# Kernel optimization log

Measured on AMD Instinct MI355X. Metric: run time of the kernel, lower is better.

## Reference

```python
"""One inference step of a hybrid diffusion / flow-matching backbone (DEPTH layers).

Each layer: adaLN-modulated pre-RMSNorm -> four parallel token mixers fed by ONE combined
input projection (A: windowed GQA with sink logits, B: bidirectional RG-LRU, C: bidirectional
gated DeltaNet, D: full GQA with 2-D axial rotary) -> per-branch projection to D_MODEL,
per-channel sigmoid-gated merge, one output projection -> gated residual -> adaLN-modulated
pre-RMSNorm -> squared-ReLU MLP -> gated residual.
Context tokens are an un-noised prefix sharing the same weights, modulated by c_ctx and
reading only context; latent tokens read all context plus latent tokens.

Inputs:
  x_prompt  (BATCH, SEQ, D_MODEL)          context tokens of new requests (group i)
  x_sample  (DEC_BATCH, DEC_SEQ, D_MODEL)  noisy latent grid tokens (group ii)
  c         (DEC_BATCH, D_MODEL)           conditioning vectors for group ii
  cache_a_k, cache_a_v (DEC_BATCH, DEPTH, PAST_LEN, A_HKV, HEAD_DIM)  mixer A context keys/values
  cache_d_k, cache_d_v (DEC_BATCH, DEPTH, PAST_LEN, D_HKV, HEAD_DIM)  mixer D context keys/values
  state_lru (DEC_BATCH, DEPTH, 2, LRU_W)                       final context RG-LRU state [fwd, bwd]
  state_gdn (DEC_BATCH, DEPTH, 2, GDN_H, GDN_DK, GDN_DV)       final context DeltaNet state [fwd, bwd]
  c_ctx     (D_MODEL,)                     learned context modulation vector
  then per-layer weights stacked on a leading DEPTH axis.
Output tuple:
  (y_prompt (BATCH, SEQ, D_MODEL), y_sample (DEC_BATCH, DEC_SEQ, D_MODEL),
   new_a_k, new_a_v (BATCH, DEPTH, SEQ, A_HKV, HEAD_DIM),
   new_d_k, new_d_v (BATCH, DEPTH, SEQ, D_HKV, HEAD_DIM),
   new_lru (BATCH, DEPTH, 2, LRU_W), new_gdn (BATCH, DEPTH, 2, GDN_H, GDN_DK, GDN_DV))
"""
import numpy as np
import jax
import jax.numpy as jnp
from jax import lax

D_MODEL = 1024
BATCH = 32
SEQ = 256
DEPTH = 2
DEC_BATCH = 2
DEC_SEQ = 4096
PAST_LEN = 512

GRID_W = 64
HEAD_DIM = 64
N_BRANCH = 4
BRANCH_W = D_MODEL // N_BRANCH
A_HQ = BRANCH_W // HEAD_DIM
A_HKV = A_HQ // 2
WINDOW = 128
Q_BLOCK = 128
LRU_W = BRANCH_W
LRU_BLOCKS = 4
LRU_BW = LRU_W // LRU_BLOCKS
LRU_C = 8.0
CONV_W = 4
CONV_LEFT = CONV_W // 2
GDN_H = 4
GDN_DK = BRANCH_W // GDN_H
GDN_DV = BRANCH_W // GDN_H
CHUNK = 64
D_HQ = BRANCH_W // HEAD_DIM
D_HKV = D_HQ // 2
D_FF = 4 * D_MODEL
ROPE_BASE = 10000.0
EPS = 1e-6
NEG = -1e30
IN_WIDTHS = (A_HQ * HEAD_DIM, A_HKV * HEAD_DIM, A_HKV * HEAD_DIM,
             LRU_W, LRU_W,
             GDN_H * GDN_DK, GDN_H * GDN_DK, GDN_H * GDN_DV, GDN_H * GDN_DV, 2 * GDN_H, 2 * GDN_H,
             D_HQ * HEAD_DIM, D_HKV * HEAD_DIM, D_HKV * HEAD_DIM)
IN_COLS = sum(IN_WIDTHS)


def split_points():
    return tuple(int(s) for s in np.cumsum(IN_WIDTHS)[:-1])


def rms_norm(x, g):
    xf = x.astype(jnp.float32)
    y = xf * lax.rsqrt(jnp.mean(xf * xf, axis=-1, keepdims=True) + EPS)
    return (y * g.astype(jnp.float32)).astype(x.dtype)


def l2_normalize(x):
    return x * lax.rsqrt(jnp.sum(x * x, axis=-1, keepdims=True) + EPS)


def modulate(x, g, shift, scale):
    return rms_norm(x, g) * (1 + scale[:, None, :]) + shift[:, None, :]


def centred_dwconv(x, w):
    T = x.shape[1]
    xp = jnp.pad(x, ((0, 0), (CONV_LEFT, CONV_W - 1 - CONV_LEFT), (0, 0)))
    return sum(xp[:, j:j + T] * w[j] for j in range(CONV_W))


def axial_rope(T):
    rows = T // GRID_W
    row = jnp.repeat(jnp.arange(rows, dtype=jnp.float32), GRID_W)
    col = jnp.tile(jnp.arange(GRID_W, dtype=jnp.float32), rows)
    n_freq = HEAD_DIM // 4
    inv = ROPE_BASE ** (-jnp.arange(n_freq, dtype=jnp.float32) / n_freq)
    ang = jnp.stack([row[:, None] * inv, col[:, None] * inv], axis=1)
    return jnp.cos(ang), jnp.sin(ang)


def apply_rope(x, cos, sin):
    T = x.shape[1]
    shp = (T,) + (1,) * (x.ndim - 3) + cos.shape[1:]
    c = cos.reshape(shp)
    s = sin.reshape(shp)
    xr = x.astype(jnp.float32).reshape(x.shape[:-1] + (2, 2, HEAD_DIM // 4))
    x1 = xr[..., 0, :]
    x2 = xr[..., 1, :]
    out = jnp.stack([x1 * c - x2 * s, x2 * c + x1 * s], axis=-2)
    return out.reshape(x.shape).astype(x.dtype)


def sink_softmax(s, sink):
    if sink is None:
        return jax.nn.softmax(s, axis=-1)
    sk = sink.astype(jnp.float32)[:, :, None, None]
    m = jnp.maximum(jnp.max(s, axis=-1, keepdims=True), sk)
    e = jnp.exp(s - m)
    return e / (jnp.sum(e, axis=-1, keepdims=True) + jnp.exp(sk - m))


def attn_heads(q, k, v, qg, kg, hq, hkv):
    B, T, _ = q.shape
    q = rms_norm(q.reshape(B, T, hkv, hq // hkv, HEAD_DIM), qg)
    k = rms_norm(k.reshape(B, T, hkv, HEAD_DIM), kg)
    return q, k, v.reshape(B, T, hkv, HEAD_DIM)


def blocked_attention(q, k, v, sink):
    B, T, HKV, G, _ = q.shape
    nb = T // Q_BLOCK
    qb = jnp.moveaxis(q.reshape(B, nb, Q_BLOCK, HKV, G, HEAD_DIM), 1, 0)
    scale = HEAD_DIM ** -0.5

    def one_block(qi):
        s = jnp.einsum("bqhgd,bkhd->bhgqk", qi, k).astype(jnp.float32) * scale
        p = sink_softmax(s, sink).astype(v.dtype)
        return jnp.einsum("bhgqk,bkhd->bqhgd", p, v)

    o = lax.map(one_block, qb)
    return jnp.moveaxis(o, 0, 1).reshape(B, T, HKV * G * HEAD_DIM)


def banded_attention(q, k, v, ck, cv, sink):
    B, T, HKV, G, _ = q.shape
    nb = T // WINDOW
    qb = q.reshape(B, nb, WINDOW, HKV, G, HEAD_DIM)

    def band(t):
        tp = jnp.pad(t, ((0, 0), (WINDOW, WINDOW), (0, 0), (0, 0))).reshape(B, nb + 2, WINDOW, HKV, HEAD_DIM)
        return jnp.concatenate([tp[:, :-2], tp[:, 1:-1], tp[:, 2:]], axis=2)

    kb, vb = band(k), band(v)
    qpos = jnp.arange(nb)[:, None] * WINDOW + jnp.arange(WINDOW)[None]
    kpos = jnp.arange(nb)[:, None] * WINDOW - WINDOW + jnp.arange(3 * WINDOW)[None]
    valid = ((kpos >= 0) & (kpos < T))[:, None, :]
    mask = valid & (jnp.abs(qpos[:, :, None] - kpos[:, None, :]) <= WINDOW)
    scale = HEAD_DIM ** -0.5
    s_loc = jnp.einsum("bnqhgd,bnkhd->bnhgqk", qb, kb).astype(jnp.float32) * scale
    s_loc = jnp.where(mask[None, :, None, None], s_loc, NEG)
    s_ctx = jnp.einsum("bnqhgd,bkhd->bnhgqk", qb, ck).astype(jnp.float32) * scale
    p = sink_softmax(jnp.concatenate([s_ctx, s_loc], axis=-1), sink).astype(v.dtype)
    C = ck.shape[1]
    o = (jnp.einsum("bnhgqk,bkhd->bnqhgd", p[..., :C], cv)
         + jnp.einsum("bnhgqk,bnkhd->bnqhgd", p[..., C:], vb))
    return o.reshape(B, T, HKV * G * HEAD_DIM)


def rglru_direction(x, wr, br, wi, bi, lam, h0):
    B, T, _ = x.shape
    xb = x.reshape(B, T, LRU_BLOCKS, LRU_BW)
    r = jax.nn.sigmoid(jnp.einsum("btnc,ncd->btnd", xb, wr).reshape(B, T, LRU_W) + br)
    i = jax.nn.sigmoid(jnp.einsum("btnc,ncd->btnd", xb, wi).reshape(B, T, LRU_W) + bi)
    log_a = -LRU_C * r * jax.nn.softplus(-lam.astype(jnp.float32))
    a = jnp.exp(log_a)
    b = jnp.sqrt(-jnp.expm1(2.0 * log_a)) * (i * x)
    a_cum, h = lax.associative_scan(lambda e1, e2: (e1[0] * e2[0], e2[0] * e1[1] + e2[1]), (a, b), axis=1)
    h = h + a_cum * h0.astype(jnp.float32)[:, None, :]
    return h, h[:, -1]


def rglru_mixer(xr, gate, lp, st0):
    x = (centred_dwconv(xr, lp["lru_conv_w"]) + lp["lru_conv_b"]).astype(jnp.float32)
    hf, sf = rglru_direction(x, lp["lru_wr"][0], lp["lru_br"][0], lp["lru_wi"][0], lp["lru_bi"][0],
                             lp["lru_lam"][0], st0[:, 0])
    hb, sb = rglru_direction(jnp.flip(x, 1), lp["lru_wr"][1], lp["lru_br"][1], lp["lru_wi"][1],
                             lp["lru_bi"][1], lp["lru_lam"][1], st0[:, 1])
    y = (hf + jnp.flip(hb, 1)) * jax.nn.gelu(gate.astype(jnp.float32))
    return y.astype(xr.dtype), jnp.stack([sf, sb], axis=1)


def gdn_chunked(q, k, v, g, beta, s0):
    B, T, H, DK = q.shape
    DV = v.shape[-1]
    N = T // CHUNK

    def chunks(t):
        return jnp.moveaxis(t.reshape((B, N, CHUNK, H) + t.shape[3:]), 3, 1)

    q, k, v, g, beta = chunks(q), chunks(k), chunks(v), chunks(g), chunks(beta)
    gc = jnp.cumsum(g, axis=-1)
    idx = jnp.arange(CHUNK)
    incl = idx[:, None] >= idx[None, :]
    strict = idx[:, None] > idx[None, :]
    decay = jnp.exp(jnp.where(incl, gc[..., :, None] - gc[..., None, :], -jnp.inf))
    kk = jnp.einsum("bhnid,bhnjd->bhnij", k, k)
    lower = jnp.eye(CHUNK, dtype=jnp.float32) + jnp.where(strict, beta[..., None] * kk * decay, 0.0)
    rhs = jnp.concatenate([v * beta[..., None], k * (beta * jnp.exp(gc))[..., None]], axis=-1)
    sol = lax.linalg.triangular_solve(lower, rhs, left_side=True, lower=True)
    u, w = sol[..., :DV], sol[..., DV:]
    qk = jnp.einsum("bhnid,bhnjd->bhnij", q, k) * decay

    def step(S, xs):
        q_i, k_i, u_i, w_i, qk_i, gc_i = xs
        v_new = u_i - jnp.einsum("bhck,bhkv->bhcv", w_i, S)
        o = (jnp.einsum("bhck,bhkv->bhcv", q_i * jnp.exp(gc_i)[..., None], S)
             + jnp.einsum("bhij,bhjv->bhiv", qk_i, v_new))
        g_last = gc_i[..., -1:]
        S = (S * jnp.exp(g_last)[..., None]
             + jnp.einsum("bhck,bhcv->bhkv", k_i * jnp.exp(g_last - gc_i)[..., None], v_new))
        return S, o

    xs = tuple(jnp.moveaxis(t, 2, 0) for t in (q, k, u, w, qk, gc))
    S, o = lax.scan(step, s0.astype(jnp.float32), xs)
    o = jnp.moveaxis(jnp.moveaxis(o, 0, 2), 1, 3).reshape(B, T, H, DV)
    return o, S


def gdn_mixer(q, k, v, z, a, bb, lp, s0):
    B, T, _ = q.shape
    qkv = jax.nn.silu(centred_dwconv(jnp.concatenate([q, k, v], axis=-1), lp["gdn_conv_w"]).astype(jnp.float32))
    q, k, v = jnp.split(qkv, (GDN_H * GDN_DK, 2 * GDN_H * GDN_DK), axis=-1)
    q = l2_normalize(q.reshape(B, T, GDN_H, GDN_DK)) * (GDN_DK ** -0.5)
    k = l2_normalize(k.reshape(B, T, GDN_H, GDN_DK))
    v = v.reshape(B, T, GDN_H, GDN_DV)
    a = a.astype(jnp.float32).reshape(B, T, 2, GDN_H)
    g = -jnp.exp(lp["gdn_a_log"].astype(jnp.float32)) * jax.nn.softplus(a + lp["gdn_dt_bias"])
    beta = jax.nn.sigmoid(bb.astype(jnp.float32).reshape(B, T, 2, GDN_H))
    of, sf = gdn_chunked(q, k, v, g[:, :, 0], beta[:, :, 0], s0[:, 0])
    fl = lambda t: jnp.flip(t, 1)
    ob, sb = gdn_chunked(fl(q), fl(k), fl(v), fl(g[:, :, 1]), fl(beta[:, :, 1]), s0[:, 1])
    o = rms_norm(of + fl(ob), lp["gdn_norm_g"]) * jax.nn.silu(z.astype(jnp.float32).reshape(B, T, GDN_H, GDN_DV))
    return o.reshape(B, T, BRANCH_W).astype(z.dtype), jnp.stack([sf, sb], axis=1)


def token_mixing(h, lp, ctx, rope):
    B, T, _ = h.shape
    (aq, ak, av, lx, lg, gq, gk, gv, gz, ga, gb, dq, dk, dv) = jnp.split(h @ lp["w_in"], split_points(), axis=-1)
    aq, ak, av = attn_heads(aq, ak, av, lp["a_qn_g"], lp["a_kn_g"], A_HQ, A_HKV)
    dq, dk, dv = attn_heads(dq, dk, dv, lp["d_qn_g"], lp["d_kn_g"], D_HQ, D_HKV)
    sink = lp["a_sink"].reshape(A_HKV, A_HQ // A_HKV)
    if ctx is None:
        o_a = blocked_attention(aq, ak, av, sink)
        o_d = blocked_attention(dq, dk, dv, None)
        lru0 = jnp.zeros((B, 2, LRU_W), jnp.float32)
        gdn0 = jnp.zeros((B, 2, GDN_H, GDN_DK, GDN_DV), jnp.float32)
    else:
        cak, cav, cdk, cdv, lru0, gdn0 = ctx
        cos, sin = rope
        o_a = banded_attention(apply_rope(aq, cos, sin), apply_rope(ak, cos, sin), av, cak, cav, sink)
        o_d = blocked_attention(apply_rope(dq, cos, sin),
                                jnp.concatenate([cdk, apply_rope(dk, cos, sin)], axis=1),
                                jnp.concatenate([cdv, dv], axis=1), None)
    o_b, lru_s = rglru_mixer(lx, lg, lp, lru0)
    o_c, gdn_s = gdn_mixer(gq, gk, gv, gz, ga, gb, lp, gdn0)
    branches = jnp.stack([o_a, o_b, o_c, o_d], axis=2)
    proj = jnp.einsum("btmc,mcd->btmd", branches, lp["w_branch"])
    gates = jax.nn.sigmoid((h @ lp["w_merge"] + lp["b_merge"]).reshape(B, T, N_BRANCH, D_MODEL))
    y = jnp.sum(gates * proj, axis=2) @ lp["w_out"]
    return y, (ak, av, dk, dv, lru_s.astype(h.dtype), gdn_s.astype(h.dtype))


def trunk_layer(x, cond, lp, ctx, rope):
    mod = jax.nn.silu(cond) @ lp["mod_w"] + lp["mod_b"]
    sh1, sc1, g1, sh2, sc2, g2 = jnp.split(mod, 6, axis=-1)
    y, new_ctx = token_mixing(modulate(x, lp["norm1_g"], sh1, sc1), lp, ctx, rope)
    x = x + g1[:, None, :] * y
    h = modulate(x, lp["norm2_g"], sh2, sc2)
    x = x + g2[:, None, :] * (jnp.square(jax.nn.relu(h @ lp["mlp_w1"])) @ lp["mlp_w2"])
    return x, new_ctx


def setup_inputs(seed: int = 0) -> dict:
    key = jax.random.key(seed)
    ks = iter(jax.random.split(key, 64))
    nrm = lambda shape, s=1.0: jax.random.normal(next(ks), shape, jnp.float32) * s
    gain = lambda shape: 1.0 + nrm(shape, 0.05)
    u = jax.random.uniform(next(ks), (DEPTH, 2, LRU_W), jnp.float32, 0.9, 0.999)
    dt = jnp.exp(jax.random.uniform(next(ks), (DEPTH, 2, GDN_H), jnp.float32, np.log(1e-3), np.log(1e-1)))
    return {
        "x_prompt": nrm((BATCH, SEQ, D_MODEL)),
        "x_sample": nrm((DEC_BATCH, DEC_SEQ, D_MODEL)),
        "c": nrm((DEC_BATCH, D_MODEL)),
        "cache_a_k": nrm((DEC_BATCH, DEPTH, PAST_LEN, A_HKV, HEAD_DIM)),
        "cache_a_v": nrm((DEC_BATCH, DEPTH, PAST_LEN, A_HKV, HEAD_DIM)),
        "cache_d_k": nrm((DEC_BATCH, DEPTH, PAST_LEN, D_HKV, HEAD_DIM)),
        "cache_d_v": nrm((DEC_BATCH, DEPTH, PAST_LEN, D_HKV, HEAD_DIM)),
        "state_lru": nrm((DEC_BATCH, DEPTH, 2, LRU_W), 0.5),
        "state_gdn": nrm((DEC_BATCH, DEPTH, 2, GDN_H, GDN_DK, GDN_DV), 0.3),
        "c_ctx": nrm((D_MODEL,)),
        "mod_w": nrm((DEPTH, D_MODEL, 6 * D_MODEL), 0.5 * D_MODEL ** -0.5),
        "mod_b": nrm((DEPTH, 6 * D_MODEL), 0.01),
        "norm1_g": gain((DEPTH, D_MODEL)),
        "norm2_g": gain((DEPTH, D_MODEL)),
        "w_in": nrm((DEPTH, D_MODEL, IN_COLS), D_MODEL ** -0.5),
        "a_qn_g": gain((DEPTH, HEAD_DIM)),
        "a_kn_g": gain((DEPTH, HEAD_DIM)),
        "a_sink": nrm((DEPTH, A_HQ)),
        "lru_conv_w": nrm((DEPTH, CONV_W, LRU_W), CONV_W ** -0.5),
        "lru_conv_b": nrm((DEPTH, LRU_W), 0.01),
        "lru_wr": nrm((DEPTH, 2, LRU_BLOCKS, LRU_BW, LRU_BW), LRU_BW ** -0.5),
        "lru_br": nrm((DEPTH, 2, LRU_W), 0.01),
        "lru_wi": nrm((DEPTH, 2, LRU_BLOCKS, LRU_BW, LRU_BW), LRU_BW ** -0.5),
        "lru_bi": nrm((DEPTH, 2, LRU_W), 0.01),
        "lru_lam": jnp.log(u) - jnp.log1p(-u),
        "gdn_conv_w": nrm((DEPTH, CONV_W, 2 * GDN_H * GDN_DK + GDN_H * GDN_DV), CONV_W ** -0.5),
        "gdn_a_log": jnp.log(jax.random.uniform(next(ks), (DEPTH, 2, GDN_H), jnp.float32, 1.0, 16.0)),
        "gdn_dt_bias": dt + jnp.log(-jnp.expm1(-dt)),
        "gdn_norm_g": gain((DEPTH, GDN_DV)),
        "d_qn_g": gain((DEPTH, HEAD_DIM)),
        "d_kn_g": gain((DEPTH, HEAD_DIM)),
        "w_branch": nrm((DEPTH, N_BRANCH, BRANCH_W, D_MODEL), BRANCH_W ** -0.5),
        "w_merge": nrm((DEPTH, D_MODEL, N_BRANCH * D_MODEL), D_MODEL ** -0.5),
        "b_merge": nrm((DEPTH, N_BRANCH * D_MODEL), 0.01),
        "w_out": nrm((DEPTH, D_MODEL, D_MODEL), D_MODEL ** -0.5),
        "mlp_w1": nrm((DEPTH, D_MODEL, D_FF), D_MODEL ** -0.5),
        "mlp_w2": nrm((DEPTH, D_FF, D_MODEL), D_FF ** -0.5),
    }


def reference(x_prompt, x_sample, c, cache_a_k, cache_a_v, cache_d_k, cache_d_v, state_lru, state_gdn,
              c_ctx, mod_w, mod_b, norm1_g, norm2_g, w_in, a_qn_g, a_kn_g, a_sink, lru_conv_w, lru_conv_b,
              lru_wr, lru_br, lru_wi, lru_bi, lru_lam, gdn_conv_w, gdn_a_log, gdn_dt_bias, gdn_norm_g,
              d_qn_g, d_kn_g, w_branch, w_merge, b_merge, w_out, mlp_w1, mlp_w2):
    def layer_params(l):
        return dict(mod_w=mod_w[l], mod_b=mod_b[l], norm1_g=norm1_g[l], norm2_g=norm2_g[l], w_in=w_in[l],
                    a_qn_g=a_qn_g[l], a_kn_g=a_kn_g[l], a_sink=a_sink[l], lru_conv_w=lru_conv_w[l],
                    lru_conv_b=lru_conv_b[l], lru_wr=lru_wr[l], lru_br=lru_br[l], lru_wi=lru_wi[l],
                    lru_bi=lru_bi[l], lru_lam=lru_lam[l], gdn_conv_w=gdn_conv_w[l], gdn_a_log=gdn_a_log[l],
                    gdn_dt_bias=gdn_dt_bias[l], gdn_norm_g=gdn_norm_g[l], d_qn_g=d_qn_g[l], d_kn_g=d_kn_g[l],
                    w_branch=w_branch[l], w_merge=w_merge[l], b_merge=b_merge[l], w_out=w_out[l],
                    mlp_w1=mlp_w1[l], mlp_w2=mlp_w2[l])

    xp = x_prompt
    ctx_tensors = []
    for l in range(DEPTH):
        xp, ctx_l = trunk_layer(xp, c_ctx[None, :], layer_params(l), None, None)
        ctx_tensors.append(ctx_l)
    new_a_k, new_a_v, new_d_k, new_d_v, new_lru, new_gdn = [jnp.stack(t, axis=1) for t in zip(*ctx_tensors)]

    rope = axial_rope(x_sample.shape[1])
    xs = x_sample
    for l in range(DEPTH):
        ctx_l = (cache_a_k[:, l], cache_a_v[:, l], cache_d_k[:, l], cache_d_v[:, l], state_lru[:, l], state_gdn[:, l])
        xs, _ = trunk_layer(xs, c, layer_params(l), ctx_l, rope)

    return (xp, xs, new_a_k, new_a_v, new_d_k, new_d_v, new_lru, new_gdn)
```

## Files before the change

kernel.hip:

```cpp
#include <hip/hip_runtime.h>
#include <hip/hip_cooperative_groups.h>
#include <cstdio>
namespace cg = cooperative_groups;

#ifndef MULTI_LAUNCH
#define MULTI_LAUNCH 0
#endif
#ifndef PHM
#define PHM 0xFFFFFFFFu
#endif
#define PHON(b) ((PHM >> (b)) & 1u)
#ifndef DUPM
#define DUPM 0u
#endif
#define NREP(b) (1 + ((DUPM >> (b)) & 1u))

typedef unsigned short u16;
using bf16x8 = __attribute__((ext_vector_type(8))) short;
using f32x4 = __attribute__((ext_vector_type(4))) float;
using u32x4 = __attribute__((ext_vector_type(4))) unsigned;
#define DI __device__ __forceinline__
#define MFMA16(a, b, c) __builtin_amdgcn_mfma_f32_16x16x32_bf16((a), (b), (c), 0, 0, 0)

constexpr int NTOK = 16384;
constexpr int DM = 1024;
constexpr int LDI = 2592;
constexpr int C_AQ = 0, C_AK = 256, C_AV = 384, C_LX = 512, C_LG = 768, C_GQ = 1024, C_GK = 1280, C_GV = 1536, C_GZ = 1792,
              C_DQ = 2048, C_DK = 2304, C_DV = 2432, C_GA = 2560, C_GB = 2568;
constexpr int NIN_PAD = 2688;

constexpr size_t WS_MOD = 0;
constexpr size_t WS_CTR = WS_MOD + 2 * 3 * 6144 * 4;
constexpr size_t WS_BAR = WS_CTR + 256;
constexpr size_t WS_LRUC = WS_BAR + 3456 * 4 + 256;
constexpr size_t WS_KC = WS_LRUC + (size_t)512 * 2 * 2 * 256 * 4;
constexpr size_t WS_GVEC = WS_KC + (size_t)16 * 512 * 64 * 2;
constexpr size_t WS_LRUW = WS_GVEC + (size_t)1024 * 2 * 256 * 4;
constexpr size_t WS_WIN = WS_LRUW + (size_t)256 * 64 * 16;
constexpr size_t WS_WM = WS_WIN + (size_t)NIN_PAD * 1024 * 2;
constexpr size_t WS_WB = WS_WM + (size_t)4096 * 1024 * 2;
constexpr size_t WS_WO = WS_WB + (size_t)4 * 1024 * 256 * 2;
constexpr size_t WS_W1 = WS_WO + (size_t)1024 * 1024 * 2;
constexpr size_t WS_W2 = WS_W1 + (size_t)4096 * 1024 * 2;
constexpr size_t WS_H = WS_W2 + (size_t)1024 * 4096 * 2;
constexpr size_t WS_BIG = WS_H + (size_t)NTOK * 1024 * 2;
constexpr size_t WS_INPROJ = WS_BIG;
constexpr size_t WS_BRANCH = WS_INPROJ + (size_t)NTOK * LDI * 2;
constexpr size_t WS_QHAT = WS_BRANCH + (size_t)NTOK * 1024 * 2;
constexpr size_t WS_KT = WS_QHAT + (size_t)1024 * 4096 * 2;
constexpr size_t WS_UW = WS_KT + (size_t)1024 * 4096 * 2;
constexpr size_t WS_QK = WS_UW + (size_t)1024 * 2 * 8192 * 2;
constexpr size_t WS_END = WS_QK + (size_t)1024 * 2 * 4096 * 2;
constexpr size_t WS_HIDDEN = WS_BIG;
constexpr size_t WS_MERGED = WS_BIG;
static_assert(WS_HIDDEN + (size_t)NTOK * 4096 * 2 <= WS_END, "hidden must fit");
static_assert(WS_END <= (size_t)256 * 1024 * 1024, "workspace budget");

constexpr size_t O_X = 0, O_AK = 16777216, O_AV = 18874368, O_DK = 20971520, O_DV = 23068672, O_LRU = 25165824, O_GDN = 25198592;

struct Params {
  const float* in[37];
  float* out;
  unsigned char* ws;
};

typedef const Params __attribute__((address_space(4)))* KP;
constexpr int SMEM_BYTES = 65536;
constexpr int DYN_LDS = SMEM_BYTES + 64;

DI int ltid() { int t = threadIdx.x; asm volatile("" : "+v"(t)); return t; }
typedef __bf16 bf16v2 __attribute__((ext_vector_type(2)));
DI u16 f2bf(float x) { __bf16 h = (__bf16)x; return __builtin_bit_cast(u16, h); }
DI float bf2f(u16 h) { return __uint_as_float(((unsigned)h) << 16); }
DI unsigned pack2(float a, float b) { bf16v2 v = {(__bf16)a, (__bf16)b}; return __builtin_bit_cast(unsigned, v); }
DI float bflo(unsigned u) { return __uint_as_float(u << 16); }
DI float bfhi(unsigned u) { return __uint_as_float(u & 0xffff0000u); }
DI float sigm(float x) { return 1.f / (1.f + __expf(-x)); }
DI float siluf_(float x) { return x / (1.f + __expf(-x)); }
DI float softplusf_(float x) { return x > 20.f ? x : log1pf(__expf(x)); }
DI float gelu_tanh(float x) { float u = 0.7978845608028654f * (x + 0.044715f * x * x * x); float t = 1.f - 2.f / (__expf(2.f * u) + 1.f); return 0.5f * x * (1.f + t); }
DI float wave_sum(float v) {
#pragma unroll
  for (int o = 32; o > 0; o >>= 1) v += __shfl_xor(v, o, 64);
  return v;
}
DI u32x4 mku4(unsigned a, unsigned b, unsigned c, unsigned d) { u32x4 v = {a, b, c, d}; return v; }
DI bf16x8 mk8(unsigned a, unsigned b, unsigned c, unsigned d) { u32x4 v = {a, b, c, d}; return __builtin_bit_cast(bf16x8, v); }
DI bf16x8 pack8(const f32x4& x, const f32x4& y) { return mk8(pack2(x[0], x[1]), pack2(x[2], x[3]), pack2(y[0], y[1]), pack2(y[2], y[3])); }
DI bf16x8 ld8(const u16* p) { return *(const bf16x8*)p; }
DI bf16x8 ldperm(const u16* p) { uint2 a = *(const uint2*)p; uint2 b = *(const uint2*)(p + 16); return mk8(a.x, a.y, b.x, b.y); }
DI int mod_group(int row) { return row < 8192 ? 0 : 1 + ((row - 8192) >> 12); }
DI const float* x_in_row(KP p, int l, int row) {
  if (l == 0) return row < 8192 ? p->in[0] + (size_t)row * DM : p->in[1] + (size_t)(row - 8192) * DM;
  return p->out + (size_t)row * DM;
}
DI unsigned swap16(unsigned u) { return (u >> 16) | (u << 16); }
DI u32x4 rev8(u32x4 v) { return mku4(swap16(v.w), swap16(v.z), swap16(v.y), swap16(v.x)); }

DI void mod_item(KP p, int item, unsigned char* smem) {
  float* sc = (float*)smem;
  float* sr = sc + 3072;
  const int tid = ltid();
  const int l = item / 96, cb = item % 96;
  for (int i = tid; i < 3072; i += 256) {
    int g = i >> 10, k = i & 1023;
    float c = g == 0 ? p->in[9][k] : p->in[2][(g - 1) * 1024 + k];
    sc[i] = siluf_(c);
  }
  __syncthreads();
  const int col = cb * 64 + (tid & 63), kg = tid >> 6;
  const float* W = p->in[10] + (size_t)l * 1024 * 6144;
  float a0 = 0.f, a1 = 0.f, a2 = 0.f;
  for (int k = kg * 256; k < kg * 256 + 256; ++k) {
    float w = W[(size_t)k * 6144 + col];
    a0 += sc[k] * w; a1 += sc[1024 + k] * w; a2 += sc[2048 + k] * w;
  }
  sr[(kg * 3 + 0) * 64 + (tid & 63)] = a0; sr[(kg * 3 + 1) * 64 + (tid & 63)] = a1; sr[(kg * 3 + 2) * 64 + (tid & 63)] = a2;
  __syncthreads();
  if (tid < 192) {
    int g = tid >> 6, cc = tid & 63;
    float s = p->in[11][l * 6144 + cb * 64 + cc];
    for (int q = 0; q < 4; ++q) s += sr[(q * 3 + g) * 64 + cc];
    ((float*)(p->ws + WS_MOD))[(l * 3 + g) * 6144 + cb * 64 + cc] = s;
  }
  __syncthreads();
}

DI void conv_tile(const float* src, int N, int k0, int n0, u16* dst, int K, bool perm, unsigned char* smem) {
  float* tile = (float*)smem;
  const int tid = ltid();
#pragma unroll
  for (int i = 0; i < 4; ++i) {
    int kr = (tid >> 4) + 16 * i, nc = (tid & 15) * 4;
    float4 v = make_float4(0.f, 0.f, 0.f, 0.f);
    if (n0 + nc < N) v = *(const float4*)(src + (size_t)(k0 + kr) * N + n0 + nc);
    tile[kr * 65 + nc] = v.x; tile[kr * 65 + nc + 1] = v.y; tile[kr * 65 + nc + 2] = v.z; tile[kr * 65 + nc + 3] = v.w;
  }
  __syncthreads();
#pragma unroll
  for (int i = 0; i < 2; ++i) {
    int n = (tid >> 3) + 32 * i, k8 = (tid & 7) * 8;
    int ng = n0 + n;
    if (ng < N) {
      int row = ng;
      if (perm) row = ng < 2048 ? ng : (ng < 2064 ? 2560 + (ng - 2048) : ng - 16);
      u32x4 o;
      o.x = pack2(tile[(k8 + 0) * 65 + n], tile[(k8 + 1) * 65 + n]);
      o.y = pack2(tile[(k8 + 2) * 65 + n], tile[(k8 + 3) * 65 + n]);
      o.z = pack2(tile[(k8 + 4) * 65 + n], tile[(k8 + 5) * 65 + n]);
      o.w = pack2(tile[(k8 + 6) * 65 + n], tile[(k8 + 7) * 65 + n]);
      *(u32x4*)(dst + (size_t)row * K + k0 + k8) = o;
    }
  }
  __syncthreads();
}

constexpr int CONV_ITEMS = 4241;
DI void convert_item(KP p, int l, int item, unsigned char* smem) {
  unsigned char* ws = p->ws;
  if (item < 656) { int kt = item / 41, nt = item % 41; conv_tile(p->in[14] + (size_t)l * 1024 * 2576, 2576, kt * 64, nt * 64, (u16*)(ws + WS_WIN), 1024, true, smem); return; }
  item -= 656;
  if (item < 1024) { int kt = item >> 6, nt = item & 63; conv_tile(p->in[32] + (size_t)l * 1024 * 4096, 4096, kt * 64, nt * 64, (u16*)(ws + WS_WM), 1024, false, smem); return; }
  item -= 1024;
  if (item < 256) { int m = item >> 6, r = item & 63, kt = r >> 4, nt = r & 15;
    conv_tile(p->in[31] + ((size_t)l * 4 + m) * 256 * 1024, 1024, kt * 64, nt * 64, (u16*)(ws + WS_WB) + (size_t)m * 1024 * 256, 256, false, smem); return; }
  item -= 256;
  if (item < 256) { int kt = item >> 4, nt = item & 15; conv_tile(p->in[34] + (size_t)l * 1024 * 1024, 1024, kt * 64, nt * 64, (u16*)(ws + WS_WO), 1024, false, smem); return; }
  item -= 256;
  if (item < 1024) { int kt = item >> 6, nt = item & 63; conv_tile(p->in[35] + (size_t)l * 1024 * 4096, 4096, kt * 64, nt * 64, (u16*)(ws + WS_W1), 1024, false, smem); return; }
  item -= 1024;
  if (item < 1024) { int kt = item >> 4, nt = item & 15; conv_tile(p->in[36] + (size_t)l * 4096 * 1024, 1024, kt * 64, nt * 64, (u16*)(ws + WS_W2), 4096, false, smem); return; }
  u32x4* z = (u32x4*)((u16*)(ws + WS_WIN) + (size_t)2576 * 1024);
  for (int i = ltid(); i < 112 * 1024 / 8; i += 256) z[i] = mku4(0, 0, 0, 0);
}

DI void lruw_item(KP p, int item) {
  const int gid = item * 256 + ltid();
  const int lane = gid & 63, fg = gid >> 6;
  const int s2 = fg & 1, j = (fg >> 1) & 3, n = (fg >> 3) & 3, g = (fg >> 5) & 1, ld_ = fg >> 6;
  const int lq = lane & 15, quad = lane >> 4;
  const float* W = (g == 0 ? p->in[20] : p->in[22]) + ((size_t)(ld_ * 4 + n) * 64) * 64 + (size_t)(s2 * 32 + quad * 8) * 64 + j * 16 + lq;
  u32x4 o = {pack2(W[0], W[64]), pack2(W[128], W[192]), pack2(W[256], W[320]), pack2(W[384], W[448])};
  ((u32x4*)(p->ws + WS_LRUW))[gid] = o;
}

template <int which>
DI void norm_item(KP p, int l, int item) {
  const int lane = ltid() & 63, wave = ltid() >> 6;
  const int row = item * 4 + wave;
  const float* x = x_in_row(p, which == 0 ? l : 2, row);
  const float* g = p->in[which == 0 ? 12 : 13] + l * 1024;
  const float* mod = (const float*)(p->ws + WS_MOD) + (l * 3 + mod_group(row)) * 6144;
  const float* sh = mod + (which == 0 ? 0 : 3072);
  const float* sc = mod + (which == 0 ? 1024 : 4096);
  f32x4 v[4]; float ss = 0.f;
#pragma unroll
  for (int i = 0; i < 4; ++i) { v[i] = *(const f32x4*)(x + i * 256 + lane * 4); ss += v[i].x * v[i].x + v[i].y * v[i].y + v[i].z * v[i].z + v[i].w * v[i].w; }
  ss = wave_sum(ss);
  const float rstd = rsqrtf(ss * (1.f / 1024.f) + 1e-6f);
  u16* H = (u16*)(p->ws + WS_H) + (size_t)row * 1024;
#pragma unroll
  for (int i = 0; i < 4; ++i) {
    int c = i * 256 + lane * 4;
    float4 gg = *(const float4*)(g + c), s1 = *(const float4*)(sc + c), s0 = *(const float4*)(sh + c);
    float y0 = v[i].x * rstd * gg.x * (1.f + s1.x) + s0.x, y1 = v[i].y * rstd * gg.y * (1.f + s1.y) + s0.y;
    float y2 = v[i].z * rstd * gg.z * (1.f + s1.z) + s0.z, y3 = v[i].w * rstd * gg.w * (1.f + s1.w) + s0.w;
    *(uint2*)(H + c) = make_uint2(pack2(y0, y1), pack2(y2, y3));
  }
}

DI int lds_byte(int r, int c) {
  int st = (r >> 4) * 2 + (c >> 5), ob = (r & 15) * 64 + (c & 31) * 2;
  return st * 1024 + (ob ^ (((ob >> 9) & 1) << 5));
}
DI void stage_rc(int b, int& R, int& C) {
  int st = b >> 10, sb = b & 1023, swz = sb ^ (((sb >> 9) & 1) << 5);
  R = (st >> 1) * 16 + (swz >> 6);
  C = (st & 1) * 32 + ((swz & 63) >> 1);
}
template <int MT, int NT, bool pre = false>
DI void gemm_acc(f32x4 (&acc)[MT][NT], const u16* __restrict__ A, int lda, const u16* __restrict__ Bt, int ldb, int K, unsigned char* smem,
                 const u16* nxtA = nullptr, int nlda = 0, const u16* nxtB = nullptr, int nldb = 0) {
  constexpr int TA = MT * 32 * 128, TB = NT * 32 * 128, STAGE = TA + TB;
  static_assert(2 * STAGE <= 65536, "LDS");
  const int tid = ltid(), lane = tid & 63, wid = tid >> 6, wm = wid >> 1, wn = wid & 1;
  const int fr = lane & 15, fq = lane >> 4;
  const u16* ga[MT]; const u16* gb[NT];
#pragma unroll
  for (int i = 0; i < MT; ++i) { int R, C; stage_rc(wid * 1024 + i * 4096 + lane * 16, R, C); ga[i] = A + (size_t)R * lda + C; }
#pragma unroll
  for (int i = 0; i < NT; ++i) { int R, C; stage_rc(wid * 1024 + i * 4096 + lane * 16, R, C); gb[i] = Bt + (size_t)R * ldb + C; }
#define GLDS_STAGE(buf, k0)                                                                                                        \
  do {                                                                                                                             \
    _Pragma("unroll") for (int i = 0; i < MT; ++i)                                                                                 \
      __builtin_amdgcn_global_load_lds((const unsigned*)(ga[i] + (k0)), (unsigned*)(smem + (buf) * STAGE + wid * 1024 + i * 4096), 16, 0, 0); \
    _Pragma("unroll") for (int i = 0; i < NT; ++i)                                                                                 \
      __builtin_amdgcn_global_load_lds((const unsigned*)(gb[i] + (k0)), (unsigned*)(smem + (buf) * STAGE + TA + wid * 1024 + i * 4096), 16, 0, 0); \
  } while (0)
  if (!pre) {
    __syncthreads();
    GLDS_STAGE(0, 0);
  }
  asm volatile("s_waitcnt vmcnt(0)" ::: "memory");
  __syncthreads();
  const int nt = K >> 6;
  for (int t = 0; t < nt; ++t) {
    const int cur = t & 1;
    if (t + 1 < nt) GLDS_STAGE(cur ^ 1, (t + 1) * 64);
    const unsigned char* sA = smem + cur * STAGE;
    const unsigned char* sB = sA + TA;
#pragma unroll
    for (int s = 0; s < 2; ++s) {
      bf16x8 bfr[NT];
#pragma unroll
      for (int j = 0; j < NT; ++j) bfr[j] = *(const bf16x8*)(sB + lds_byte(wn * NT * 16 + j * 16 + fr, s * 32 + fq * 8));
#pragma unroll
      for (int i = 0; i < MT; ++i) {
        bf16x8 af = *(const bf16x8*)(sA + lds_byte(wm * MT * 16 + i * 16 + fr, s * 32 + fq * 8));
#pragma unroll
        for (int j = 0; j < NT; ++j) acc[i][j] = MFMA16(af, bfr[j], acc[i][j]);
      }
    }
    asm volatile("s_waitcnt vmcnt(0)" ::: "memory");
    __syncthreads();
  }
  if (nxtA) {
#pragma unroll
    for (int i = 0; i < MT; ++i) { int R, C; stage_rc(wid * 1024 + i * 4096 + lane * 16, R, C);
      __builtin_amdgcn_global_load_lds((const unsigned*)(nxtA + (unsigned)(R * nlda + C)), (unsigned*)(smem + wid * 1024 + i * 4096), 16, 0, 0); }
#pragma unroll
    for (int i = 0; i < NT; ++i) { int R, C; stage_rc(wid * 1024 + i * 4096 + lane * 16, R, C);
      __builtin_amdgcn_global_load_lds((const unsigned*)(nxtB + (unsigned)(R * nldb + C)), (unsigned*)(smem + TA + wid * 1024 + i * 4096), 16, 0, 0); }
  }
#undef GLDS_STAGE
}

template <int MT, int NT>
DI void gemm_prefetch(const u16* A, int lda, const u16* Bt, int ldb, unsigned char* smem) {
  constexpr int TA = MT * 32 * 128;
  const int tid = ltid(), lane = tid & 63, wid = tid >> 6;
  __syncthreads();
#pragma unroll
  for (int i = 0; i < MT; ++i) { int R, C; stage_rc(wid * 1024 + i * 4096 + lane * 16, R, C);
    __builtin_amdgcn_global_load_lds((const unsigned*)(A + (unsigned)(R * lda + C)), (unsigned*)(smem + wid * 1024 + i * 4096), 16, 0, 0); }
#pragma unroll
  for (int i = 0; i < NT; ++i) { int R, C; stage_rc(wid * 1024 + i * 4096 + lane * 16, R, C);
    __builtin_amdgcn_global_load_lds((const unsigned*)(Bt + (unsigned)(R * ldb + C)), (unsigned*)(smem + TA + wid * 1024 + i * 4096), 16, 0, 0); }
}

template <int MT, int NT> DI void zero_acc(f32x4 (&acc)[MT][NT]) {
#pragma unroll
  for (int i = 0; i < MT; ++i)
#pragma unroll
    for (int j = 0; j < NT; ++j) acc[i][j] = f32x4{0.f, 0.f, 0.f, 0.f};
}

#define EPI_LOOP(MT, NT)                                                          \
  const int tid_ = ltid(), lane_ = tid_ & 63, wave_ = tid_ >> 6;                   \
  const int wm_ = wave_ >> 1, wn_ = wave_ & 1, lq_ = lane_ & 15, quad_ = lane_ >> 4; \
  _Pragma("unroll") for (int i = 0; i < MT; ++i)                                   \
  _Pragma("unroll") for (int j = 0; j < NT; ++j)                                   \
  _Pragma("unroll") for (int r = 0; r < 4; ++r)
#define EPI_ROW(m0, MT) ((m0) + wm_ * (MT) * 16 + i * 16 + quad_ * 4 + r)
#define EPI_COL(n0, NT) ((n0) + wn_ * (NT) * 16 + j * 16 + lq_)

constexpr int GMT = 4;
DI void inproj_item(KP p, int mt, int nt, unsigned char* smem) {
  const int m0 = mt * (GMT * 32), n0 = nt * 128;
  f32x4 acc[GMT][4]; zero_acc<GMT, 4>(acc);
  gemm_acc<GMT, 4>(acc, (const u16*)(p->ws + WS_H) + (size_t)m0 * 1024, 1024, (const u16*)(p->ws + WS_WIN) + (size_t)n0 * 1024, 1024, 1024, smem);
  u16* C = (u16*)(p->ws + WS_INPROJ);
  EPI_LOOP(GMT, 4) { int row = EPI_ROW(m0, GMT), col = EPI_COL(n0, 4); if (col < LDI) C[(size_t)row * LDI + col] = f2bf(acc[i][j][r]); }
}

DI void merge_item(KP p, int l, int mt, int nt, unsigned char* smem) {
  const int m0 = mt * 128, n0 = nt * 128;
  const u16* H = (const u16*)(p->ws + WS_H) + (size_t)m0 * 1024;
  const u16* BR = (const u16*)(p->ws + WS_BRANCH) + (size_t)m0 * 1024;
  const float* bm = p->in[33] + l * 4096;
  const u16* WM = (const u16*)(p->ws + WS_WM) + (size_t)n0 * 1024;
  const u16* WB = (const u16*)(p->ws + WS_WB) + (size_t)n0 * 256;
  unsigned am[4][4][2];
#pragma unroll
  for (int i = 0; i < 4; ++i)
#pragma unroll
    for (int j = 0; j < 4; ++j) { am[i][j][0] = 0u; am[i][j][1] = 0u; }
  gemm_prefetch<4, 4>(BR, 1024, WB, 256, smem);
#pragma unroll 1
  for (int m = 0; m < 4; ++m) {
    f32x4 acc[4][4]; zero_acc<4, 4>(acc);
    gemm_acc<4, 4, true>(acc, BR + m * 256, 1024, WB + (size_t)m * 1024 * 256, 256, 256, smem, H, 1024, WM + (size_t)m * 1024 * 1024, 1024);
    unsigned pp[4][4][2];
#pragma unroll
    for (int i = 0; i < 4; ++i)
#pragma unroll
      for (int j = 0; j < 4; ++j) { pp[i][j][0] = pack2(acc[i][j][0], acc[i][j][1]); pp[i][j][1] = pack2(acc[i][j][2], acc[i][j][3]); }
    zero_acc<4, 4>(acc);
    gemm_acc<4, 4, true>(acc, H, 1024, WM + (size_t)m * 1024 * 1024, 1024, 1024, smem,
                         m < 3 ? BR + (m + 1) * 256 : nullptr, 1024, WB + (size_t)(m + 1) * 1024 * 256, 256);
    {
      const int tid_ = ltid(), wn_ = (tid_ >> 6) & 1, lq_ = tid_ & 15;
      float bias4[4];
#pragma unroll
      for (int j = 0; j < 4; ++j) bias4[j] = bm[m * 1024 + n0 + wn_ * 64 + j * 16 + lq_];
#pragma unroll
      for (int i = 0; i < 4; ++i) {
#pragma unroll
        for (int j = 0; j < 4; ++j) {
          float v0 = bflo(am[i][j][0]) + sigm(acc[i][j][0] + bias4[j]) * bflo(pp[i][j][0]);
          float v1 = bfhi(am[i][j][0]) + sigm(acc[i][j][1] + bias4[j]) * bfhi(pp[i][j][0]);
          float v2 = bflo(am[i][j][1]) + sigm(acc[i][j][2] + bias4[j]) * bflo(pp[i][j][1]);
          float v3 = bfhi(am[i][j][1]) + sigm(acc[i][j][3] + bias4[j]) * bfhi(pp[i][j][1]);
          am[i][j][0] = pack2(v0, v1); am[i][j][1] = pack2(v2, v3);
          asm volatile("" : "+v"(am[i][j][0]), "+v"(am[i][j][1]));
          __builtin_amdgcn_sched_barrier(0);
        }
      }
    }
  }
  u16* C = (u16*)(p->ws + WS_MERGED);
  EPI_LOOP(4, 4) { int row = EPI_ROW(m0, 4), col = EPI_COL(n0, 4); const unsigned w = am[i][j][r >> 1]; C[(size_t)row * 1024 + col] = (u16)((r & 1) ? (w >> 16) : (w & 0xffffu)); }
}

DI void wout_item(KP p, int l, int mt, int nt, unsigned char* smem) {
  const int m0 = mt * (GMT * 32), n0 = nt * 128;
  f32x4 acc[GMT][4]; zero_acc<GMT, 4>(acc);
  gemm_acc<GMT, 4>(acc, (const u16*)(p->ws + WS_MERGED) + (size_t)m0 * 1024, 1024, (const u16*)(p->ws + WS_WO) + (size_t)n0 * 1024, 1024, 1024, smem);
  const float* g1 = (const float*)(p->ws + WS_MOD) + (l * 3 + mod_group(m0)) * 6144 + 2048;
  EPI_LOOP(GMT, 4) { int row = EPI_ROW(m0, GMT), col = EPI_COL(n0, 4); p->out[(size_t)row * DM + col] = x_in_row(p, l, row)[col] + g1[col] * acc[i][j][r]; }
}

DI void w1_item(KP p, int mt, int nt, unsigned char* smem) {
  const int m0 = mt * (GMT * 32), n0 = nt * 128;
  f32x4 acc[GMT][4]; zero_acc<GMT, 4>(acc);
  gemm_acc<GMT, 4>(acc, (const u16*)(p->ws + WS_H) + (size_t)m0 * 1024, 1024, (const u16*)(p->ws + WS_W1) + (size_t)n0 * 1024, 1024, 1024, smem);
  u16* C = (u16*)(p->ws + WS_HIDDEN);
  EPI_LOOP(GMT, 4) { int row = EPI_ROW(m0, GMT), col = EPI_COL(n0, 4); float v = fmaxf(acc[i][j][r], 0.f); C[(size_t)row * 4096 + col] = f2bf(v * v); }
}

DI void w2_item(KP p, int l, int mt, int nt, unsigned char* smem) {
  const int m0 = mt * (GMT * 32), n0 = nt * 128;
  f32x4 acc[GMT][4]; zero_acc<GMT, 4>(acc);
  gemm_acc<GMT, 4>(acc, (const u16*)(p->ws + WS_HIDDEN) + (size_t)m0 * 4096, 4096, (const u16*)(p->ws + WS_W2) + (size_t)n0 * 4096, 4096, 4096, smem);
  const float* g2 = (const float*)(p->ws + WS_MOD) + (l * 3 + mod_group(m0)) * 6144 + 5120;
  EPI_LOOP(GMT, 4) { int row = EPI_ROW(m0, GMT), col = EPI_COL(n0, 4); float* o = p->out + (size_t)row * DM + col; *o = *o + g2[col] * acc[i][j][r]; }
}

DI void prep_item(KP p, int l, int item) {
  const int lane = ltid() & 63, wave = ltid() >> 6;
  const int row = item * 4 + wave;
  const bool lat = row >= 8192;
  u16* R = (u16*)(p->ws + WS_INPROJ) + (size_t)row * LDI;
  float cs = 1.f, sn = 0.f;
  if (lat) {
    int t = (row - 8192) & 4095;
    int pos = (lane < 32) ? (t >> 6) : (t & 63);
    float inv = __expf(-(float)(lane & 15) * (9.210340371976184f / 16.f));
    float ang = (float)pos * inv;
    cs = __cosf(ang); sn = __sinf(ang);
  }
  const int b = row >> 8, t = row & 255;
  float hv[12], vv4[4];
#pragma unroll
  for (int hh = 0; hh < 12; ++hh) {
    const int col = hh < 4 ? C_AQ + hh * 64 : (hh < 6 ? C_AK + (hh - 4) * 64 : (hh < 10 ? C_DQ + (hh - 6) * 64 : C_DK + (hh - 10) * 64));
    hv[hh] = bf2f(R[col + lane]);
  }
  vv4[0] = bf2f(R[C_AV + lane]); vv4[1] = bf2f(R[C_AV + 64 + lane]); vv4[2] = bf2f(R[C_DV + lane]); vv4[3] = bf2f(R[C_DV + 64 + lane]);
#pragma unroll
  for (int hh = 0; hh < 12; ++hh) {
    int col; const float* g;
    if (hh < 4) { col = C_AQ + hh * 64; g = p->in[15] + l * 64; }
    else if (hh < 6) { col = C_AK + (hh - 4) * 64; g = p->in[16] + l * 64; }
    else if (hh < 10) { col = C_DQ + (hh - 6) * 64; g = p->in[29] + l * 64; }
    else { col = C_DK + (hh - 10) * 64; g = p->in[30] + l * 64; }
    float v = hv[hh];
    float ss = wave_sum(v * v);
    float y = v * rsqrtf(ss * (1.f / 64.f) + 1e-6f) * g[lane];
    if (lat) {
      float yp = __shfl_xor(y, 16, 64);
      y = ((lane & 31) < 16) ? (y * cs - yp * sn) : (y * cs + yp * sn);
    } else {
      if (hh == 4 || hh == 5) p->out[O_AK + ((size_t)(b * 2 + l) * 256 + t) * 128 + (hh - 4) * 64 + lane] = y;
      if (hh >= 10) p->out[O_DK + ((size_t)(b * 2 + l) * 256 + t) * 128 + (hh - 10) * 64 + lane] = y;
    }
    R[col + lane] = f2bf(y);
  }
  if (!lat) {
    size_t o = ((size_t)(b * 2 + l) * 256 + t) * 128;
    p->out[O_AV + o + lane] = vv4[0]; p->out[O_AV + o + 64 + lane] = vv4[1];
    p->out[O_DV + o + lane] = vv4[2]; p->out[O_DV + o + 64 + lane] = vv4[3];
  }
}

DI void kvc_item(KP p, int l, int item) {
  u16* KC = (u16*)(p->ws + WS_KC);
#pragma unroll
  for (int it = 0; it < 8; ++it) {
    int idx4 = item * 2048 + it * 256 + ltid();
    int e = idx4 * 4;
    int d = e & 63, key = (e >> 6) & 511, sel = e >> 15;
    int kv = sel & 1, kvh = (sel >> 1) & 1, b = (sel >> 2) & 1, mixer = sel >> 3;
    const float* srcb = mixer ? (kv ? p->in[6] : p->in[5]) : (kv ? p->in[4] : p->in[3]);
    const float* src = srcb + ((size_t)((b * 2 + l) * 512 + key) * 2 + kvh) * 64 + d;
    float4 v = *(const float4*)src;
    *(uint2*)(KC + e) = make_uint2(pack2(v.x, v.y), pack2(v.z, v.w));
  }
}

DI void attn_item(KP p, int l, int it, unsigned char* smem) {
  u16* sK = (u16*)smem;
  u16* sVt = sK + 64 * 72;
  const int tid = ltid(), lane = tid & 63, wave = tid >> 6, lq = lane & 15, quad = lane >> 4;
  int kind, b, qh, qb;
  if (it < 512) { kind = it >> 8; int r = it & 255; b = r >> 7; qh = (r >> 5) & 3; qb = r & 31; }
  else { int r = it - 512; kind = 2 + (r >> 8); r &= 255; b = r >> 3; qh = (r >> 1) & 3; qb = r & 1; }
  const bool isD = (kind == 0 || kind == 3), lat = kind < 2;
  const int seqrow0 = lat ? 8192 + b * 4096 : b * 256;
  const int q0 = qb * 128, kvh = qh >> 1;
  const int qcol = (isD ? C_DQ : C_AQ) + qh * 64, kcol = (isD ? C_DK : C_AK) + kvh * 64, vcol = (isD ? C_DV : C_AV) + kvh * 64;
  const int ocol = (isD ? 768 : 0) + qh * 64;
  const int ncache = lat ? 8 : 0;
  int kt_lo = 0, kt_hi = lat ? 64 : 4;
  if (kind == 1) { kt_lo = max(0, 2 * qb - 2); kt_hi = min(64, 2 * qb + 4); }
  const int ntiles = ncache + kt_hi - kt_lo;
  const bool band = (kind == 1);
  const u16* INP = (const u16*)(p->ws + WS_INPROJ);
  const u16* KCk = (const u16*)(p->ws + WS_KC) + (size_t)((((isD ? 1 : 0) * 2 + b) * 2 + kvh) * 2) * 512 * 64;
  const u16* KCv = KCk + 512 * 64;
  const float sinkv = isD ? -1e30f : p->in[17][l * 4 + qh];

  bf16x8 qf[2][2];
#pragma unroll
  for (int nt = 0; nt < 2; ++nt)
#pragma unroll
    for (int s = 0; s < 2; ++s) qf[nt][s] = ld8(INP + (size_t)(seqrow0 + q0 + wave * 32 + nt * 16 + lq) * LDI + qcol + s * 32 + quad * 8);
  float mrun[2], lsum[2];
  f32x4 oacc[4][2];
#pragma unroll
  for (int nt = 0; nt < 2; ++nt) { mrun[nt] = sinkv; lsum[nt] = (!isD && quad == 0) ? 1.f : 0.f; }
#pragma unroll
  for (int dt = 0; dt < 4; ++dt)
#pragma unroll
    for (int nt = 0; nt < 2; ++nt) oacc[dt][nt] = f32x4{0.f, 0.f, 0.f, 0.f};

  const int key = tid >> 2, seg = (tid & 3) * 16;
  u32x4 rk[2], rv[2];
  auto tile_ptrs = [&](int t, const u16*& kp, const u16*& vp) {
    if (t < ncache) { kp = KCk + (size_t)(t * 64 + key) * 64 + seg; vp = KCv + (size_t)(t * 64 + key) * 64 + seg; }
    else { const u16* rowp = INP + (size_t)(seqrow0 + (kt_lo + t - ncache) * 64 + key) * LDI; kp = rowp + kcol + seg; vp = rowp + vcol + seg; }
  };
  { const u16 *kp, *vp; tile_ptrs(0, kp, vp); rk[0] = *(const u32x4*)kp; rk[1] = *(const u32x4*)(kp + 8); rv[0] = *(const u32x4*)vp; rv[1] = *(const u32x4*)(vp + 8); }
  for (int t = 0; t < ntiles; ++t) {
    __syncthreads();
    *(u32x4*)(sK + key * 72 + seg) = rk[0]; *(u32x4*)(sK + key * 72 + seg + 8) = rk[1];
    {
      unsigned vv[8] = {rv[0].x, rv[0].y, rv[0].z, rv[0].w, rv[1].x, rv[1].y, rv[1].z, rv[1].w};
#pragma unroll
      for (int e = 0; e < 8; ++e) { sVt[(seg + 2 * e) * 72 + key] = (u16)(vv[e] & 0xffffu); sVt[(seg + 2 * e + 1) * 72 + key] = (u16)(vv[e] >> 16); }
    }
    __syncthreads();
    if (t + 1 < ntiles) { const u16 *kp, *vp; tile_ptrs(t + 1, kp, vp); rk[0] = *(const u32x4*)kp; rk[1] = *(const u32x4*)(kp + 8); rv[0] = *(const u32x4*)vp; rv[1] = *(const u32x4*)(vp + 8); }
    f32x4 sacc[4][2];
#pragma unroll
    for (int mt = 0; mt < 4; ++mt) {
      sacc[mt][0] = f32x4{0.f, 0.f, 0.f, 0.f}; sacc[mt][1] = f32x4{0.f, 0.f, 0.f, 0.f};
#pragma unroll
      for (int s = 0; s < 2; ++s) {
        bf16x8 ka = ld8(sK + (mt * 16 + lq) * 72 + s * 32 + quad * 8);
        sacc[mt][0] = MFMA16(ka, qf[0][s], sacc[mt][0]);
        sacc[mt][1] = MFMA16(ka, qf[1][s], sacc[mt][1]);
      }
    }
    const bool masked_tile = band && t >= ncache;
    const int kbase = (kt_lo + t - ncache) * 64;
    bf16x8 pf[2][2];
#pragma unroll
    for (int nt = 0; nt < 2; ++nt) {
      const int qi = q0 + wave * 32 + nt * 16 + lq;
      float tmax = -1e30f;
#pragma unroll
      for (int mt = 0; mt < 4; ++mt)
#pragma unroll
        for (int r = 0; r < 4; ++r) {
          float s = sacc[mt][nt][r] * 0.125f;
          if (masked_tile) { int kj = kbase + mt * 16 + quad * 4 + r; int dlt = qi - kj; if (dlt > 128 || dlt < -128) s = -1e30f; }
          sacc[mt][nt][r] = s; tmax = fmaxf(tmax, s);
        }
      tmax = fmaxf(tmax, __shfl_xor(tmax, 16, 64)); tmax = fmaxf(tmax, __shfl_xor(tmax, 32, 64));
      const float mnew = fmaxf(mrun[nt], tmax);
      const float alpha = __expf(mrun[nt] - mnew);
      float ps = 0.f;
#pragma unroll
      for (int mt = 0; mt < 4; ++mt)
#pragma unroll
        for (int r = 0; r < 4; ++r) { float e = __expf(sacc[mt][nt][r] - mnew); sacc[mt][nt][r] = e; ps += e; }
      lsum[nt] = lsum[nt] * alpha + ps; mrun[nt] = mnew;
#pragma unroll
      for (int dt = 0; dt < 4; ++dt)
#pragma unroll
        for (int r = 0; r < 4; ++r) oacc[dt][nt][r] *= alpha;
      pf[nt][0] = pack8(sacc[0][nt], sacc[1][nt]);
      pf[nt][1] = pack8(sacc[2][nt], sacc[3][nt]);
    }
#pragma unroll
    for (int dt = 0; dt < 4; ++dt)
#pragma unroll
      for (int s2 = 0; s2 < 2; ++s2) {
        bf16x8 va = ldperm(sVt + (dt * 16 + lq) * 72 + s2 * 32 + quad * 4);
        oacc[dt][0] = MFMA16(va, pf[0][s2], oacc[dt][0]);
        oacc[dt][1] = MFMA16(va, pf[1][s2], oacc[dt][1]);
      }
  }
  u16* BR = (u16*)(p->ws + WS_BRANCH);
#pragma unroll
  for (int nt = 0; nt < 2; ++nt) {
    float lt = lsum[nt]; lt += __shfl_xor(lt, 16, 64); lt += __shfl_xor(lt, 32, 64);
    const float inv = 1.f / lt;
    const size_t row = seqrow0 + q0 + wave * 32 + nt * 16 + lq;
#pragma unroll
    for (int dt = 0; dt < 4; ++dt)
      *(uint2*)(BR + row * 1024 + ocol + dt * 16 + quad * 4) = make_uint2(pack2(oacc[dt][nt][0] * inv, oacc[dt][nt][1] * inv), pack2(oacc[dt][nt][2] * inv, oacc[dt][nt][3] * inv));
  }
  __syncthreads();
}

DI int lru_xoff(int t, int c) { return t * 256 + (c ^ ((t & 7) << 3)); }
template <bool FINAL>
DI void lru_item(KP p, int l, int ci, unsigned char* smem) {
  u16* sxb = (u16*)smem;
  u16* sla = sxb + 32 * 256;
  u16* sbv = sla + 32 * 256;
  u16* shf = sbv + 32 * 256;
  const int tid = ltid(), ch = tid, lane = tid & 63, n = tid >> 6, lq = lane & 15, quad = lane >> 4;
  const int r0 = ci * 32;
  const bool lat = r0 >= 8192;
  int b, T, seqrow0;
  if (!lat) { b = r0 >> 8; T = 256; seqrow0 = b * 256; } else { b = (r0 - 8192) >> 12; T = 4096; seqrow0 = 8192 + b * 4096; }
  const int t0 = r0 - seqrow0;
  const u16* INP = (const u16*)(p->ws + WS_INPROJ);
  __syncthreads();
  {
    const float* cw = p->in[18] + l * 4 * 256;
    const float w0 = cw[ch], w1 = cw[256 + ch], w2 = cw[512 + ch], w3 = cw[768 + ch], cb = p->in[19][l * 256 + ch];
    auto ld = [&](int t) -> float { return (t >= 0 && t < T) ? bf2f(INP[(size_t)(seqrow0 + t) * LDI + C_LX + ch]) : 0.f; };
    float xin[35];
#pragma unroll
    for (int q = 0; q < 35; ++q) xin[q] = ld(t0 - 2 + q);
#pragma unroll
    for (int t = 0; t < 32; ++t) sxb[lru_xoff(t, ch)] = f2bf(xin[t] * w0 + xin[t + 1] * w1 + xin[t + 2] * w2 + xin[t + 3] * w3 + cb);
  }
  __syncthreads();
  const int nch = T / 32, c = t0 / 32;
  float* LC = (float*)(p->ws + WS_LRUC);
  bf16x8 af[2][2];
#pragma unroll
  for (int mt = 0; mt < 2; ++mt)
#pragma unroll
    for (int s2 = 0; s2 < 2; ++s2) af[mt][s2] = ld8(sxb + lru_xoff(mt * 16 + lq, n * 64 + s2 * 32 + quad * 8));
  for (int dir = 0; dir < 2; ++dir) {
    bf16x8 wf[2][4][2];
    {
      const u32x4* WF = (const u32x4*)(p->ws + WS_LRUW);
#pragma unroll
      for (int g = 0; g < 2; ++g)
#pragma unroll
        for (int j = 0; j < 4; ++j)
#pragma unroll
          for (int s2 = 0; s2 < 2; ++s2)
            wf[g][j][s2] = __builtin_bit_cast(bf16x8, WF[(size_t)((((((l * 2 + dir) * 2 + g) * 4 + n) * 4 + j) * 2 + s2)) * 64 + lane]);
    }
#pragma unroll
    for (int j = 0; j < 4; ++j) {
      f32x4 acc[2][2];
#pragma unroll
      for (int g = 0; g < 2; ++g) {
        f32x4 a0 = {0.f, 0.f, 0.f, 0.f}, a1 = {0.f, 0.f, 0.f, 0.f};
#pragma unroll
        for (int s2 = 0; s2 < 2; ++s2) { a0 = MFMA16(af[0][s2], wf[g][j][s2], a0); a1 = MFMA16(af[1][s2], wf[g][j][s2], a1); }
        acc[g][0] = a0; acc[g][1] = a1;
      }
      const int cc = n * 64 + j * 16 + lq;
      const float br = p->in[21][(l * 2 + dir) * 256 + cc], bi = p->in[23][(l * 2 + dir) * 256 + cc];
      const float sp = softplusf_(-p->in[24][(l * 2 + dir) * 256 + cc]);
#pragma unroll
      for (int mt = 0; mt < 2; ++mt)
#pragma unroll
        for (int r = 0; r < 4; ++r) {
          const int t = mt * 16 + quad * 4 + r;
          const float la = -8.f * sigm(acc[0][mt][r] + br) * sp;
          const float xt = bf2f(sxb[lru_xoff(t, cc)]);
          const float bb = sqrtf(-expm1f(2.f * la)) * sigm(acc[1][mt][r] + bi) * xt;
          sla[t * 256 + cc] = f2bf(la); sbv[t * 256 + cc] = f2bf(bb);
        }
    }
    __syncthreads();
    float h = 0.f, lasum = 0.f;
    if (FINAL) {
      h = lat ? p->in[7][((b * 2 + l) * 2 + dir) * 256 + ch] : 0.f;
      const int ncar = dir == 0 ? c : nch - 1 - c;
      const int cstart = dir == 0 ? ci - c : ci - c + nch - 1, cstep = dir == 0 ? 1 : -1;
      for (int q0 = 0; q0 < ncar; q0 += 16) {
        float ca[16], chh[16];
#pragma unroll
        for (int q = 0; q < 16; ++q) {
          const int qq = q0 + q < ncar ? q0 + q : ncar - 1;
          const float* C = LC + ((size_t)((cstart + cstep * qq) * 2 + dir) * 2) * 256;
          ca[q] = C[ch]; chh[q] = C[256 + ch];
        }
#pragma unroll
        for (int q = 0; q < 16; ++q) if (q0 + q < ncar) h = ca[q] * h + chh[q];
      }
    }
#pragma unroll 1
    for (int s8 = 0; s8 < 32; s8 += 16) {
      float gv[16];
      if (FINAL && dir == 1) {
#pragma unroll
        for (int q = 0; q < 16; ++q) gv[q] = bf2f(INP[(size_t)(r0 + 31 - s8 - q) * LDI + C_LG + ch]);
      }
#pragma unroll
      for (int q = 0; q < 16; ++q) {
        const int st = s8 + q;
        const int t = dir == 0 ? st : 31 - st;
        const float la = bf2f(sla[t * 256 + ch]);
        h = __expf(la) * h + bf2f(sbv[t * 256 + ch]);
        lasum += la;
        if (FINAL) {
          if (dir == 0) shf[t * 256 + ch] = f2bf(h);
          else ((u16*)(p->ws + WS_BRANCH))[(size_t)(r0 + t) * 1024 + 256 + ch] = f2bf((bf2f(shf[t * 256 + ch]) + h) * gelu_tanh(gv[q]));
        }
      }
    }
    if (!FINAL) { float* C = LC + ((size_t)(ci * 2 + dir) * 2) * 256; C[ch] = __expf(lasum); C[256 + ch] = h; }
    else if (!lat) {
      if (dir == 0 && c == nch - 1) p->out[O_LRU + ((size_t)(b * 2 + l) * 2 + 0) * 256 + ch] = h;
      if (dir == 1 && c == 0) p->out[O_LRU + ((size_t)(b * 2 + l) * 2 + 1) * 256 + ch] = h;
    }
    __syncthreads();
  }
}

template <int DIR, bool ISW>
DI void gdn_solve(const float* L, const u16* src, const float* sb_, const float* se_, u16* UW) {
  float sol[64];
#pragma unroll
  for (int i = 0; i < 64; ++i) {
    float s = bf2f(src[(DIR == 0 ? i : 63 - i) * 72]) * sb_[i];
    if (ISW) s *= se_[i];
    float s0 = 0.f, s1 = 0.f, s2 = 0.f, s3 = 0.f;
#pragma unroll
    for (int j4 = 0; j4 < (i + 3) / 4; ++j4) {
      float4 lv = *(const float4*)(L + i * 64 + j4 * 4);
      if (j4 * 4 + 0 < i) s0 += lv.x * sol[j4 * 4 + 0];
      if (j4 * 4 + 1 < i) s1 += lv.y * sol[j4 * 4 + 1];
      if (j4 * 4 + 2 < i) s2 += lv.z * sol[j4 * 4 + 2];
      if (j4 * 4 + 3 < i) s3 += lv.w * sol[j4 * 4 + 3];
      if ((j4 & 3) == 3) asm volatile("" ::: "memory");
    }
    s -= (s0 + s1) + (s2 + s3);
    sol[i] = s;
    UW[i * 128] = f2bf(s);
    asm volatile("" ::: "memory");
  }
}

DI void gdn1_item(KP p, int l, int item, unsigned char* smem) {
  const int cgi = item >> 2, hd = item & 3;
  u16* sq = (u16*)smem; u16* sk = sq + 64 * 72; u16* sv = sk + 64 * 72;
  float* sL = (float*)(smem + 27648);
  float* sgc = (float*)(smem + 60416);
  float* sbeta = sgc + 128;
  float* sge = sbeta + 128;
  const int tid = ltid(), lane = tid & 63, wave = tid >> 6, lq = lane & 15, quad = lane >> 4;
  const int r0 = cgi * 64;
  const bool lat = r0 >= 8192;
  int T, seqrow0;
  if (!lat) { T = 256; seqrow0 = (r0 >> 8) * 256; } else { T = 4096; seqrow0 = 8192 + ((r0 - 8192) >> 12) * 4096; }
  const int t0 = r0 - seqrow0;
  const u16* INP = (const u16*)(p->ws + WS_INPROJ);
  u16* QHAT = (u16*)(p->ws + WS_QHAT) + (size_t)item * 4096;
  {
    const int d = lane, tb = wave * 16;
#pragma unroll
    for (int mat = 0; mat < 3; ++mat) {
      const int col = C_GQ + mat * 256 + hd * 64 + d, wc = mat * 256 + hd * 64 + d;
      const float* cw = p->in[25] + (size_t)l * 4 * 768;
      const float w0 = cw[wc], w1 = cw[768 + wc], w2 = cw[1536 + wc], w3 = cw[2304 + wc];
      auto ld = [&](int t) -> float { return (t >= 0 && t < T) ? bf2f(INP[(size_t)(seqrow0 + t) * LDI + col]) : 0.f; };
      float xin[19];
#pragma unroll
      for (int q = 0; q < 19; ++q) xin[q] = ld(t0 + tb - 2 + q);
      u16* dst = mat == 0 ? sq : (mat == 1 ? sk : sv);
#pragma unroll
      for (int tt = 0; tt < 16; ++tt) {
        const int t = tb + tt;
        float v = siluf_(xin[tt] * w0 + xin[tt + 1] * w1 + xin[tt + 2] * w2 + xin[tt + 3] * w3);
        if (mat < 2) { float ss = wave_sum(v * v); v *= rsqrtf(ss + 1e-6f) * (mat == 0 ? 0.125f : 1.f); }
        u16 hb = f2bf(v);
        dst[t * 72 + d] = hb;
        if (mat == 0) QHAT[t * 64 + d] = hb;
      }
    }
  }
  if (tid < 128) {
    const int dir = tid >> 6, c = tid & 63;
    const int tok = dir == 0 ? c : 63 - c;
    const u16* R = INP + (size_t)(r0 + tok) * LDI;
    const float ga = bf2f(R[C_GA + dir * 4 + hd]), gb = bf2f(R[C_GB + dir * 4 + hd]);
    const float g = -__expf(p->in[26][(l * 2 + dir) * 4 + hd]) * softplusf_(ga + p->in[27][(l * 2 + dir) * 4 + hd]);
    float gc = g;
#pragma unroll
    for (int o = 1; o < 64; o <<= 1) { float tt = __shfl_up(gc, o, 64); if (lane >= o) gc += tt; }
    const float glast = __shfl(gc, 63, 64);
    sgc[dir * 64 + c] = gc; sbeta[dir * 64 + c] = sigm(gb); sge[dir * 64 + c] = __expf(gc);
    float* gv = (float*)(p->ws + WS_GVEC) + (size_t)(item * 2 + dir) * 256;
    gv[c] = __expf(gc); gv[64 + c] = __expf(glast - gc); if (c == 0) gv[128] = __expf(glast);
  }
  __syncthreads();
  {
    const int dk = tid >> 2, c0 = (tid & 3) * 16;
    unsigned w[8];
#pragma unroll
    for (int e = 0; e < 8; ++e) w[e] = (unsigned)sk[(c0 + 2 * e) * 72 + dk] | ((unsigned)sk[(c0 + 2 * e + 1) * 72 + dk] << 16);
    u16* KT = (u16*)(p->ws + WS_KT) + (size_t)item * 4096 + dk * 64 + c0;
    *(u32x4*)KT = mku4(w[0], w[1], w[2], w[3]); *(u32x4*)(KT + 8) = mku4(w[4], w[5], w[6], w[7]);
  }
  {
    const int i0 = wave * 16;
    f32x4 akk[4], aqk[4];
#pragma unroll
    for (int nt = 0; nt < 4; ++nt) { akk[nt] = f32x4{0.f, 0.f, 0.f, 0.f}; aqk[nt] = f32x4{0.f, 0.f, 0.f, 0.f}; }
#pragma unroll
    for (int s = 0; s < 2; ++s) {
      bf16x8 ak = ld8(sk + (i0 + lq) * 72 + s * 32 + quad * 8), aq = ld8(sq + (i0 + lq) * 72 + s * 32 + quad * 8);
#pragma unroll
      for (int nt = 0; nt < 4; ++nt) { bf16x8 bk = ld8(sk + (nt * 16 + lq) * 72 + s * 32 + quad * 8); akk[nt] = MFMA16(ak, bk, akk[nt]); aqk[nt] = MFMA16(aq, bk, aqk[nt]); }
    }
    u16* QKf = (u16*)(p->ws + WS_QK) + (size_t)(item * 2 + 0) * 4096;
    u16* QKb = (u16*)(p->ws + WS_QK) + (size_t)(item * 2 + 1) * 4096;
#pragma unroll
    for (int nt = 0; nt < 4; ++nt)
#pragma unroll
      for (int r = 0; r < 4; ++r) {
        const int i = i0 + quad * 4 + r, j = nt * 16 + lq, ib = 63 - i, jb = 63 - j;
        const float kkv = akk[nt][r], qkv = aqk[nt][r];
        if (j < i) sL[i * 64 + j] = sbeta[i] * kkv * __expf(sgc[i] - sgc[j]);
        if (j > i) sL[4096 + ib * 64 + jb] = sbeta[64 + ib] * kkv * __expf(sgc[64 + ib] - sgc[64 + jb]);
        QKf[i * 64 + j] = f2bf(j <= i ? qkv * __expf(sgc[i] - sgc[j]) : 0.f);
        QKb[ib * 64 + jb] = f2bf(j >= i ? qkv * __expf(sgc[64 + ib] - sgc[64 + jb]) : 0.f);
      }
  }
  __syncthreads();
  {
    const int col = tid & 127;
    u16* UW = (u16*)(p->ws + WS_UW) + (size_t)(item * 2 + (tid >> 7)) * 8192 + col;
    if (tid < 128) { if (col < 64) gdn_solve<0, false>(sL, sv + col, sbeta, sge, UW); else gdn_solve<0, true>(sL, sk + (col - 64), sbeta, sge, UW); }
    else { if (col < 64) gdn_solve<1, false>(sL + 4096, sv + col, sbeta + 64, sge + 64, UW); else gdn_solve<1, true>(sL + 4096, sk + (col - 64), sbeta + 64, sge + 64, UW); }
  }
  __syncthreads();
}

DI void gdn2_item(KP p, int l, int item, unsigned char* smem, bool dostore) {
  u16* sW = (u16*)smem; u16* sQ = sW + 64 * 72; u16* sQK = sQ + 64 * 72; u16* sKT = sQK + 64 * 72; u16* sU = sKT + 64 * 72;
  float* sg = (float*)(smem + 46080);
  const int tid = ltid(), lane = tid & 63, wave = tid >> 6, lq = lane & 15, quad = lane >> 4;
  int b, hd, dir; bool lat;
  if (item < 16) { lat = true; b = item >> 3; hd = (item >> 1) & 3; dir = item & 1; }
  else { lat = false; int r = item - 16; b = r >> 3; hd = (r >> 1) & 3; dir = r & 1; }
  const int nch = lat ? 64 : 4, cg0 = lat ? 128 + b * 64 : b * 4;
  f32x4 st[4];
#pragma unroll
  for (int kt = 0; kt < 4; ++kt)
#pragma unroll
    for (int r = 0; r < 4; ++r)
      st[kt][r] = lat ? p->in[8][((size_t)(((b * 2 + l) * 2 + dir) * 4 + hd) * 64 + kt * 16 + quad * 4 + r) * 64 + wave * 16 + lq] : 0.f;
  const int lrow = tid >> 2, seg = (tid & 3) * 16;
  u32x4 rW[2], rQ[2], rQK[2], rKT[2], rU[2]; float rg = 0.f;
  const u16* UWb = (const u16*)(p->ws + WS_UW); const u16* QHb = (const u16*)(p->ws + WS_QHAT);
  const u16* KTb = (const u16*)(p->ws + WS_KT); u16* QKb = (u16*)(p->ws + WS_QK);
  const float* GV = (const float*)(p->ws + WS_GVEC);
  auto gload = [&](int n) {
    const int cgi = dir == 0 ? cg0 + n : cg0 + nch - 1 - n;
    const size_t prob = (size_t)cgi * 4 + hd, pd = prob * 2 + dir;
    const u16* u = UWb + (pd * 64 + lrow) * 128 + seg;
    rU[0] = *(const u32x4*)u; rU[1] = *(const u32x4*)(u + 8); rW[0] = *(const u32x4*)(u + 64); rW[1] = *(const u32x4*)(u + 72);
    const u16* q = QHb + (prob * 64 + (dir ? 63 - lrow : lrow)) * 64 + seg;
    rQ[0] = *(const u32x4*)q; rQ[1] = *(const u32x4*)(q + 8);
    const u16* qk = QKb + (pd * 64 + lrow) * 64 + seg;
    rQK[0] = *(const u32x4*)qk; rQK[1] = *(const u32x4*)(qk + 8);
    const u16* kt = KTb + (prob * 64 + lrow) * 64 + (dir ? 48 - seg : seg);
    u32x4 a = *(const u32x4*)kt, bb = *(const u32x4*)(kt + 8);
    if (dir) { rKT[0] = rev8(bb); rKT[1] = rev8(a); } else { rKT[0] = a; rKT[1] = bb; }
    rg = GV[pd * 256 + (tid & 255)];
  };
  gload(0);
  for (int n = 0; n < nch; ++n) {
    const int cgi = dir == 0 ? cg0 + n : cg0 + nch - 1 - n;
    const size_t pd = ((size_t)cgi * 4 + hd) * 2 + dir;
    __syncthreads();
    *(u32x4*)(sW + lrow * 72 + seg) = rW[0]; *(u32x4*)(sW + lrow * 72 + seg + 8) = rW[1];
    *(u32x4*)(sQ + lrow * 72 + seg) = rQ[0]; *(u32x4*)(sQ + lrow * 72 + seg + 8) = rQ[1];
    *(u32x4*)(sQK + lrow * 72 + seg) = rQK[0]; *(u32x4*)(sQK + lrow * 72 + seg + 8) = rQK[1];
    *(u32x4*)(sKT + lrow * 72 + seg) = rKT[0]; *(u32x4*)(sKT + lrow * 72 + seg + 8) = rKT[1];
    *(u32x4*)(sU + lrow * 72 + seg) = rU[0]; *(u32x4*)(sU + lrow * 72 + seg + 8) = rU[1];
    sg[tid] = rg;
    __syncthreads();
    if (n + 1 < nch) gload(n + 1);
    const float elast = sg[128];
    bf16x8 sB[2] = {pack8(st[0], st[1]), pack8(st[2], st[3])};
    f32x4 vn[4], oo[4];
#pragma unroll
    for (int mt = 0; mt < 4; ++mt) {
      f32x4 acc = {0.f, 0.f, 0.f, 0.f}, acq = {0.f, 0.f, 0.f, 0.f};
#pragma unroll
      for (int s2 = 0; s2 < 2; ++s2) {
        acc = MFMA16(ldperm(sW + (mt * 16 + lq) * 72 + s2 * 32 + quad * 4), sB[s2], acc);
        acq = MFMA16(ldperm(sQ + (mt * 16 + lq) * 72 + s2 * 32 + quad * 4), sB[s2], acq);
      }
#pragma unroll
      for (int r = 0; r < 4; ++r) {
        const int c = mt * 16 + quad * 4 + r;
        vn[mt][r] = bf2f(sU[c * 72 + wave * 16 + lq]) - acc[r];
        oo[mt][r] = acq[r] * sg[c];
      }
    }
    bf16x8 vB[2] = {pack8(vn[0], vn[1]), pack8(vn[2], vn[3])};
#pragma unroll
    for (int mt = 0; mt < 4; ++mt) {
#pragma unroll
      for (int s2 = 0; s2 < 2; ++s2) oo[mt] = MFMA16(ldperm(sQK + (mt * 16 + lq) * 72 + s2 * 32 + quad * 4), vB[s2], oo[mt]);
    }
    f32x4 vs[4];
#pragma unroll
    for (int mt = 0; mt < 4; ++mt)
#pragma unroll
      for (int r = 0; r < 4; ++r) vs[mt][r] = vn[mt][r] * sg[64 + mt * 16 + quad * 4 + r];
    bf16x8 vsB[2] = {pack8(vs[0], vs[1]), pack8(vs[2], vs[3])};
#pragma unroll
    for (int kt = 0; kt < 4; ++kt) {
      f32x4 acc = {0.f, 0.f, 0.f, 0.f};
#pragma unroll
      for (int s2 = 0; s2 < 2; ++s2) acc = MFMA16(ldperm(sKT + (kt * 16 + lq) * 72 + s2 * 32 + quad * 4), vsB[s2], acc);
#pragma unroll
      for (int r = 0; r < 4; ++r) st[kt][r] = elast * st[kt][r] + acc[r];
    }
    u16* O = QKb + pd * 4096;
    if (dostore) {
#pragma unroll
    for (int mt = 0; mt < 4; ++mt)
#pragma unroll
      for (int r = 0; r < 4; ++r) O[(mt * 16 + quad * 4 + r) * 64 + wave * 16 + lq] = f2bf(oo[mt][r]);
    }
  }
  if (!lat && dostore) {
#pragma unroll
    for (int kt = 0; kt < 4; ++kt)
#pragma unroll
      for (int r = 0; r < 4; ++r)
        p->out[O_GDN + ((size_t)(((b * 2 + l) * 2 + dir) * 4 + hd) * 64 + kt * 16 + quad * 4 + r) * 64 + wave * 16 + lq] = st[kt][r];
  }
  __syncthreads();
}

DI void gdnfin_item(KP p, int l, int item) {
  const int cgi = item >> 2, hd = item & 3;
  const int lane = ltid() & 63, wave = ltid() >> 6;
  const u16* Of = (const u16*)(p->ws + WS_QK) + (size_t)(item * 2 + 0) * 4096;
  const u16* Ob = (const u16*)(p->ws + WS_QK) + (size_t)(item * 2 + 1) * 4096;
  const float gn = p->in[28][l * 64 + lane];
  float ov[16], zv[16];
#pragma unroll
  for (int q = 0; q < 16; ++q) {
    const int c = wave * 16 + q;
    ov[q] = bf2f(Of[c * 64 + lane]) + bf2f(Ob[(63 - c) * 64 + lane]);
    zv[q] = bf2f(((const u16*)(p->ws + WS_INPROJ))[((size_t)cgi * 64 + c) * LDI + C_GZ + hd * 64 + lane]);
  }
#pragma unroll
  for (int q = 0; q < 16; ++q) {
    const int c = wave * 16 + q;
    const size_t row = (size_t)cgi * 64 + c;
    float o = ov[q];
    float ss = wave_sum(o * o);
    float z = zv[q];
    float y = o * rsqrtf(ss * (1.f / 64.f) + 1e-6f) * gn * siluf_(z);
    ((u16*)(p->ws + WS_BRANCH))[row * 1024 + 512 + hd * 64 + lane] = f2bf(y);
  }
}


#define XB_TMO      128
#define XB_XCNT(j)  (256  + 64 * (j))
#define XB_XSUB(j)  (1280 + 64 * (j))
#define XB_XGEN(j)  (2304 + 64 * (j))
#define XB_TOP      3328
#define XB_TOPGEN   3392
#define XB_SPIN_CAP (1u << 20)
#define LAS __attribute__((address_space(3)))
DI unsigned xb_ld(unsigned* q) { return __hip_atomic_load(q, __ATOMIC_RELAXED, __HIP_MEMORY_SCOPE_AGENT); }
DI unsigned xb_add(unsigned* q, unsigned v) { return __hip_atomic_fetch_add(q, v, __ATOMIC_RELAXED, __HIP_MEMORY_SCOPE_AGENT); }
DI unsigned xb_xcc_id() { return (unsigned)__builtin_amdgcn_s_getreg((3 << 11) | 20) & 0xFu; }
#define XB_SPIN(cond, bar) do { unsigned _sp = 0; while (cond) { __builtin_amdgcn_s_sleep(1); \
    if ((++_sp & 255u) == 0u) { if (xb_ld(&(bar)[XB_TMO])) break; if (_sp > XB_SPIN_CAP) { atomicAdd(&(bar)[XB_TMO], 1u); break; } } } } while (0)
DI void xcd_barrier_complete(unsigned* bar, unsigned x, unsigned& nloc, unsigned& nx) {
  const unsigned G = gridDim.x;
  unsigned sum, cnt, mine, sp = 0u;
  for (;;) {
    sum = 0u; cnt = 0u; mine = 0u;
#pragma unroll
    for (unsigned j = 0; j < 16; ++j) { const unsigned c = xb_ld(&bar[XB_XCNT(j)]); sum += c; cnt += (c > 0u) ? 1u : 0u; mine = (j == x) ? c : mine; }
    if (sum == G) break;
    __builtin_amdgcn_s_sleep(1);
    if ((++sp & 255u) == 0u) { if (xb_ld(&bar[XB_TMO])) break; if (sp > XB_SPIN_CAP) { atomicAdd(&bar[XB_TMO], 1u); break; } }
  }
  nloc = mine > 0u ? mine : 1u; nx = cnt > 0u ? cnt : 1u;
}
DI void xcd_barrier(unsigned* bar, volatile LAS unsigned* st) {
  asm volatile("s_waitcnt vmcnt(0)" ::: "memory");
  __syncthreads();
  if (ltid() == 0) {
    const unsigned x = xb_xcc_id();
    __builtin_amdgcn_s_waitcnt(0);
    unsigned nloc = st[0], nx = st[1];
    if (nloc == 0u) { xcd_barrier_complete(bar, x, nloc, nx); st[0] = nloc; st[1] = nx; }
    const unsigned old = xb_add(&bar[XB_XSUB(x)], 1u);
    const unsigned gen = old / nloc;
    if (old + 1u == (gen + 1u) * nloc) {
      __builtin_amdgcn_fence(__ATOMIC_RELEASE, "agent");
      asm volatile("s_waitcnt vmcnt(0)" ::: "memory");
      const unsigned og = xb_add(&bar[XB_TOP], 1u);
      const unsigned tg = og / nx;
      if (og + 1u == (tg + 1u) * nx) xb_add(&bar[XB_TOPGEN], 1u);
      else XB_SPIN(xb_ld(&bar[XB_TOPGEN]) == tg, bar);
      __builtin_amdgcn_fence(__ATOMIC_ACQUIRE, "agent");
      xb_add(&bar[XB_XGEN(x)], 1u);
      asm volatile("s_waitcnt vmcnt(0)" ::: "memory");
    } else {
      XB_SPIN(xb_ld(&bar[XB_XGEN(x)]) == gen, bar);
      __builtin_amdgcn_fence(__ATOMIC_ACQUIRE, "agent");
      asm volatile("s_waitcnt vmcnt(0)" ::: "memory");
    }
  }
  __syncthreads();
}


#define FOR_TILES(MTI, NTI, SM, SN, CALL)                                                      \
  do {                                                                                         \
    if (G % 8 != 0) { for (int it_ = B; it_ < (MTI) * (NTI); it_ += G) { const int mt = it_ / (NTI), nt = it_ % (NTI); CALL; } } \
    else {                                                                                     \
      const int xcd_ = B & 7, j_ = B >> 3, J_ = G >> 3;                                        \
      const int nsm_ = ((MTI) + (SM) - 1) / (SM), nsn_ = ((NTI) + (SN) - 1) / (SN);            \
      for (int s_ = xcd_; s_ < nsm_ * nsn_; s_ += 8) {                                         \
        const int sm_ = s_ / nsn_, sn_ = s_ % nsn_;                                            \
        for (int t_ = j_; t_ < (SM) * (SN); t_ += J_) {                                        \
          const int mt = sm_ * (SM) + t_ / (SN), nt = sn_ * (SN) + t_ % (SN);                  \
          if (mt < (MTI) && nt < (NTI)) { CALL; }                                              \
        }                                                                                      \
      }                                                                                        \
    }                                                                                          \
  } while (0)

constexpr int NPHASE = 21;
__global__ void __launch_bounds__(256, 2) mk(Params p_unused, int ph_lo, int ph_hi) {
  extern __shared__ __attribute__((aligned(1024))) unsigned char smem[];
  int& s_item = *(int*)(smem + SMEM_BYTES);
  u32x4& xb_words = *(u32x4*)(smem + SMEM_BYTES + 16);
  const int G = gridDim.x, B = blockIdx.x;
  const bool fused = ph_hi - ph_lo > 1;
  if (fused) {
    if (ltid() == 0) { xb_words = u32x4{0u, 0u, 0u, 0u}; (void)xb_add(&((unsigned*)(((KP)__builtin_amdgcn_kernarg_segment_ptr())->ws + WS_BAR))[XB_XCNT(xb_xcc_id())], 1u); }
    __syncthreads();
  }
  for (int ph = ph_lo; ph < ph_hi; ++ph) {
    KP p = (KP)__builtin_amdgcn_kernarg_segment_ptr();
    asm volatile("" : "+s"(p));
    if (ph == 0) {
      for (int it = B; it < 192 + CONV_ITEMS + 64; it += G) { for (int rep = 0; rep < NREP(0); ++rep) { if (it < 192) mod_item(p, it, smem); else if (it < 192 + CONV_ITEMS) convert_item(p, 0, it - 192, smem); else lruw_item(p, it - 192 - CONV_ITEMS); } }
    } else {
      const int l = (ph - 1) / 10, sub = (ph - 1) % 10;
      switch (sub) {
        case 0:
          for (int it = B; it < 4096 + (l ? CONV_ITEMS : 0); it += G) { for (int rep = 0; rep < NREP(0); ++rep) { if (it < 4096) norm_item<0>(p, l, it); else convert_item(p, l, it - 4096, smem); } }
          break;
        case 1: FOR_TILES(128, 21, 8, 7, inproj_item(p, mt, nt, smem)); break;
        case 2:
          for (int it = B; it < 1024 + 512 + 64 + 4096; it += G) {
            if (it < 1024) { for (int rep = 0; rep < NREP(4); ++rep) gdn1_item(p, l, it, smem); }
            else if (it < 1536) { for (int rep = 0; rep < NREP(5); ++rep) lru_item<false>(p, l, it - 1024, smem); }
            else if (it < 1600) { if (PHON(6)) kvc_item(p, l, it - 1536); }
            else if (PHON(6)) prep_item(p, l, it - 1600);
          }
          break;
        case 3: {
          int* ctr = (int*)(p->ws + WS_CTR) + l;
          for (;;) {
            __syncthreads();
            if (ltid() == 0) s_item = atomicAdd(ctr, 1);
            __syncthreads();
            const int it = s_item;
            if (it >= 16 + 256 + 256 + 256 + 512 + 512) break;
            if (it < 16) { for (int rep = 0; rep < NREP(7); ++rep) gdn2_item(p, l, it, smem, rep == NREP(7) - 1); }
            else if (it < 272) { for (int rep = 0; rep < NREP(8); ++rep) attn_item(p, l, it - 16, smem); }
            else if (it < 528) { for (int rep = 0; rep < NREP(6); ++rep) gdn2_item(p, l, it - 272 + 16, smem, rep == NREP(6) - 1); }
            else if (it < 784) { for (int rep = 0; rep < NREP(8); ++rep) attn_item(p, l, it - 528 + 256, smem); }
            else if (it < 1296) { for (int rep = 0; rep < NREP(9); ++rep) lru_item<true>(p, l, it - 784, smem); }
            else for (int rep = 0; rep < NREP(8); ++rep) attn_item(p, l, it - 1296 + 512, smem);
          }
        } break;
        case 4: for (int it = B; it < 1024; it += G) for (int rep = 0; rep < NREP(0); ++rep) gdnfin_item(p, l, it); break;
        case 5: FOR_TILES(128, 8, 8, 8, merge_item(p, l, mt, nt, smem)); break;
        case 6: FOR_TILES(128, 8, 8, 8, wout_item(p, l, mt, nt, smem)); break;
        case 7: for (int it = B; it < 4096; it += G) for (int rep = 0; rep < NREP(0); ++rep) norm_item<1>(p, l, it); break;
        case 8: FOR_TILES(128, 32, 8, 8, w1_item(p, mt, nt, smem)); break;
        case 9: FOR_TILES(128, 8, 8, 8, w2_item(p, l, mt, nt, smem)); break;
      }
    }
    if (ph + 1 < ph_hi) {
      if (ph == ph_lo) cg::this_grid().sync();
      else for (int rep = 0; rep < NREP(1); ++rep) xcd_barrier((unsigned*)(p->ws + WS_BAR), (volatile LAS unsigned*)&xb_words);
    }
  }
}

extern "C" void kernel_launch(void* const* d_in, const int* in_sizes, int n_in, void* d_out, int out_size, void* d_ws, size_t ws_size, hipStream_t stream) {
  static int grid_blocks = 0;
  if (!grid_blocks) {
    int dev = 0, cus = 0, per_cu = 0;
    (void)hipGetDevice(&dev);
    (void)hipDeviceGetAttribute(&cus, hipDeviceAttributeMultiprocessorCount, dev);
    if (hipFuncSetAttribute((const void*)mk, hipFuncAttributeMaxDynamicSharedMemorySize, DYN_LDS) != hipSuccess) fprintf(stderr, "kernel_launch: hipFuncSetAttribute failed\n");
    (void)hipOccupancyMaxActiveBlocksPerMultiprocessor(&per_cu, mk, 256, DYN_LDS);
    if (per_cu < 1) per_cu = 1;
    if (per_cu > 2) per_cu = 2;
    grid_blocks = cus * per_cu;
    if (ws_size < WS_END) fprintf(stderr, "kernel_launch: workspace too small: %zu < %zu\n", ws_size, (size_t)WS_END);
  }
  if (hipMemsetAsync((char*)d_ws + WS_CTR, 0, 256 + 3456 * 4 + 256, stream) != hipSuccess) fprintf(stderr, "kernel_launch: memset failed\n");
  Params p{};
  for (int i = 0; i < 37; ++i) p.in[i] = (const float*)d_in[i];
  p.out = (float*)d_out; p.ws = (unsigned char*)d_ws;
#if MULTI_LAUNCH
  for (int ph = 0; ph < NPHASE; ++ph) hipLaunchKernelGGL(mk, dim3(grid_blocks), dim3(256), DYN_LDS, stream, p, ph, ph + 1);
#else
  int lo = 0, hi = NPHASE;
  void* args[] = {&p, &lo, &hi};
  hipError_t e = hipLaunchCooperativeKernel((void*)mk, dim3(grid_blocks), dim3(256), args, DYN_LDS, stream);
  if (e != hipSuccess) fprintf(stderr, "cooperative launch failed: %s (grid %d)\n", hipGetErrorString(e), grid_blocks);
#endif
}
```

Measured before the change: 2.751 ms.

## Move GDN output to parallel finalize pass, pre-transpose V, and batch two rows per wave

The sequential gated-DeltaNet scan no longer computes per-chunk outputs. It only writes the per-chunk state and the corrected values to workspace, double-buffering its global loads two chunks ahead. A new parallel finalize pass computes the intra- and inter-chunk outputs with MFMA and sums both directions. Latent and cached V are also written pre-transposed into a new workspace buffer, so attention can skip the LDS transpose scatter. Norm and prep items now handle two rows per wave, and the NREP duplication loops are dropped in several phases. Together this shortens the serial critical path, in exchange for extra workspace traffic and a larger finalize step.

```diff
diff --git a/kernel.hip b/kernel.hip
--- a/kernel.hip
+++ b/kernel.hip
@@ -36,7 +36,8 @@
 constexpr size_t WS_KC = WS_LRUC + (size_t)512 * 2 * 2 * 256 * 4;
 constexpr size_t WS_GVEC = WS_KC + (size_t)16 * 512 * 64 * 2;
 constexpr size_t WS_LRUW = WS_GVEC + (size_t)1024 * 2 * 256 * 4;
-constexpr size_t WS_WIN = WS_LRUW + (size_t)256 * 64 * 16;
+constexpr size_t WS_VT = WS_LRUW + (size_t)256 * 64 * 16;
+constexpr size_t WS_WIN = WS_VT + (size_t)8 * 64 * 4608 * 2;
 constexpr size_t WS_WM = WS_WIN + (size_t)NIN_PAD * 1024 * 2;
 constexpr size_t WS_WB = WS_WM + (size_t)4096 * 1024 * 2;
 constexpr size_t WS_WO = WS_WB + (size_t)4 * 1024 * 256 * 2;
@@ -186,26 +187,38 @@
 
 template <int which>
 DI void norm_item(KP p, int l, int item) {
-  const int lane = ltid() & 63, wave = ltid() >> 6;
-  const int row = item * 4 + wave;
-  const float* x = x_in_row(p, which == 0 ? l : 2, row);
+  const int tid = ltid(), lane = tid & 63, wave = tid >> 6;
   const float* g = p->in[which == 0 ? 12 : 13] + l * 1024;
-  const float* mod = (const float*)(p->ws + WS_MOD) + (l * 3 + mod_group(row)) * 6144;
-  const float* sh = mod + (which == 0 ? 0 : 3072);
-  const float* sc = mod + (which == 0 ? 1024 : 4096);
-  f32x4 v[4]; float ss = 0.f;
-#pragma unroll
-  for (int i = 0; i < 4; ++i) { v[i] = *(const f32x4*)(x + i * 256 + lane * 4); ss += v[i].x * v[i].x + v[i].y * v[i].y + v[i].z * v[i].z + v[i].w * v[i].w; }
-  ss = wave_sum(ss);
-  const float rstd = rsqrtf(ss * (1.f / 1024.f) + 1e-6f);
-  u16* H = (u16*)(p->ws + WS_H) + (size_t)row * 1024;
-#pragma unroll
-  for (int i = 0; i < 4; ++i) {
-    int c = i * 256 + lane * 4;
-    float4 gg = *(const float4*)(g + c), s1 = *(const float4*)(sc + c), s0 = *(const float4*)(sh + c);
-    float y0 = v[i].x * rstd * gg.x * (1.f + s1.x) + s0.x, y1 = v[i].y * rstd * gg.y * (1.f + s1.y) + s0.y;
-    float y2 = v[i].z * rstd * gg.z * (1.f + s1.z) + s0.z, y3 = v[i].w * rstd * gg.w * (1.f + s1.w) + s0.w;
-    *(uint2*)(H + c) = make_uint2(pack2(y0, y1), pack2(y2, y3));
+  f32x4 v[2][4]; float ss[2] = {0.f, 0.f};
+#pragma unroll
+  for (int h = 0; h < 2; ++h) {
+    const int row = item * 8 + wave * 2 + h;
+    const float* x = x_in_row(p, which == 0 ? l : 2, row);
+#pragma unroll
+    for (int i = 0; i < 4; ++i) v[h][i] = *(const f32x4*)(x + i * 256 + lane * 4);
+  }
+#pragma unroll
+  for (int h = 0; h < 2; ++h) {
+#pragma unroll
+    for (int i = 0; i < 4; ++i) ss[h] += v[h][i].x * v[h][i].x + v[h][i].y * v[h][i].y + v[h][i].z * v[h][i].z + v[h][i].w * v[h][i].w;
+    ss[h] = wave_sum(ss[h]);
+  }
+#pragma unroll
+  for (int h = 0; h < 2; ++h) {
+    const int row = item * 8 + wave * 2 + h;
+    const float* mod = (const float*)(p->ws + WS_MOD) + (l * 3 + mod_group(row)) * 6144;
+    const float* sh = mod + (which == 0 ? 0 : 3072);
+    const float* sc = mod + (which == 0 ? 1024 : 4096);
+    const float rstd = rsqrtf(ss[h] * (1.f / 1024.f) + 1e-6f);
+    u16* H = (u16*)(p->ws + WS_H) + (size_t)row * 1024;
+#pragma unroll
+    for (int i = 0; i < 4; ++i) {
+      int c = i * 256 + lane * 4;
+      float4 gg = *(const float4*)(g + c), s1 = *(const float4*)(sc + c), s0 = *(const float4*)(sh + c);
+      float y0 = v[h][i].x * rstd * gg.x * (1.f + s1.x) + s0.x, y1 = v[h][i].y * rstd * gg.y * (1.f + s1.y) + s0.y;
+      float y2 = v[h][i].z * rstd * gg.z * (1.f + s1.z) + s0.z, y3 = v[h][i].w * rstd * gg.w * (1.f + s1.w) + s0.w;
+      *(uint2*)(H + c) = make_uint2(pack2(y0, y1), pack2(y2, y3));
+    }
   }
 }
 
@@ -386,11 +399,16 @@
   EPI_LOOP(GMT, 4) { int row = EPI_ROW(m0, GMT), col = EPI_COL(n0, 4); float* o = p->out + (size_t)row * DM + col; *o = *o + g2[col] * acc[i][j][r]; }
 }
 
-DI void prep_item(KP p, int l, int item) {
-  const int lane = ltid() & 63, wave = ltid() >> 6;
-  const int row = item * 4 + wave;
+DI void prep_load(const u16* R, int lane, float (&hv)[12], float (&vv4)[4]) {
+#pragma unroll
+  for (int hh = 0; hh < 12; ++hh) {
+    const int col = hh < 4 ? C_AQ + hh * 64 : (hh < 6 ? C_AK + (hh - 4) * 64 : (hh < 10 ? C_DQ + (hh - 6) * 64 : C_DK + (hh - 10) * 64));
+    hv[hh] = bf2f(R[col + lane]);
+  }
+  vv4[0] = bf2f(R[C_AV + lane]); vv4[1] = bf2f(R[C_AV + 64 + lane]); vv4[2] = bf2f(R[C_DV + lane]); vv4[3] = bf2f(R[C_DV + 64 + lane]);
+}
+DI void prep_token(KP p, int l, int row, int lane, u16* R, const float (&hv)[12], const float (&vv4)[4]) {
   const bool lat = row >= 8192;
-  u16* R = (u16*)(p->ws + WS_INPROJ) + (size_t)row * LDI;
   float cs = 1.f, sn = 0.f;
   if (lat) {
     int t = (row - 8192) & 4095;
@@ -400,13 +418,6 @@
     cs = __cosf(ang); sn = __sinf(ang);
   }
   const int b = row >> 8, t = row & 255;
-  float hv[12], vv4[4];
-#pragma unroll
-  for (int hh = 0; hh < 12; ++hh) {
-    const int col = hh < 4 ? C_AQ + hh * 64 : (hh < 6 ? C_AK + (hh - 4) * 64 : (hh < 10 ? C_DQ + (hh - 6) * 64 : C_DK + (hh - 10) * 64));
-    hv[hh] = bf2f(R[col + lane]);
-  }
-  vv4[0] = bf2f(R[C_AV + lane]); vv4[1] = bf2f(R[C_AV + 64 + lane]); vv4[2] = bf2f(R[C_DV + lane]); vv4[3] = bf2f(R[C_DV + 64 + lane]);
 #pragma unroll
   for (int hh = 0; hh < 12; ++hh) {
     int col; const float* g;
@@ -426,11 +437,28 @@
     }
     R[col + lane] = f2bf(y);
   }
+  if (lat) {
+    const int bl = (row - 8192) >> 12, tl = (row - 8192) & 4095;
+    u16* VT = (u16*)(p->ws + WS_VT) + (size_t)lane * 4608 + 512 + tl;
+#pragma unroll
+    for (int q = 0; q < 4; ++q)
+      VT[(size_t)(((q >> 1) * 2 + bl) * 2 + (q & 1)) * 64 * 4608] = f2bf(vv4[q]);
+  }
   if (!lat) {
     size_t o = ((size_t)(b * 2 + l) * 256 + t) * 128;
     p->out[O_AV + o + lane] = vv4[0]; p->out[O_AV + o + 64 + lane] = vv4[1];
     p->out[O_DV + o + lane] = vv4[2]; p->out[O_DV + o + 64 + lane] = vv4[3];
   }
+}
+DI void prep_item(KP p, int l, int item) {
+  const int tid = ltid(), lane = tid & 63, wave = tid >> 6;
+  const int row0 = item * 8 + wave * 2;
+  u16* R0 = (u16*)(p->ws + WS_INPROJ) + (size_t)row0 * LDI;
+  u16* R1 = R0 + LDI;
+  float hv0[12], vv0[4], hv1[12], vv1[4];
+  prep_load(R0, lane, hv0, vv0); prep_load(R1, lane, hv1, vv1);
+  prep_token(p, l, row0, lane, R0, hv0, vv0);
+  prep_token(p, l, row0 + 1, lane, R1, hv1, vv1);
 }
 
 DI void kvc_item(KP p, int l, int item) {
@@ -445,6 +473,10 @@
     const float* src = srcb + ((size_t)((b * 2 + l) * 512 + key) * 2 + kvh) * 64 + d;
     float4 v = *(const float4*)src;
     *(uint2*)(KC + e) = make_uint2(pack2(v.x, v.y), pack2(v.z, v.w));
+    if (kv) {
+      u16* VT = (u16*)(p->ws + WS_VT) + ((size_t)((mixer * 2 + b) * 2 + kvh) * 64 + d) * 4608 + key;
+      VT[0] = f2bf(v.x); VT[4608] = f2bf(v.y); VT[2 * 4608] = f2bf(v.z); VT[3 * 4608] = f2bf(v.w);
+    }
   }
 }
 
@@ -486,15 +518,21 @@
 
   const int key = tid >> 2, seg = (tid & 3) * 16;
   u32x4 rk[2], rv[2];
+  const u16* VTp = (const u16*)(p->ws + WS_VT) + ((size_t)(((isD ? 1 : 0) * 2 + b) * 2 + kvh) * 64 + key) * 4608 + seg;
   auto tile_ptrs = [&](int t, const u16*& kp, const u16*& vp) {
-    if (t < ncache) { kp = KCk + (size_t)(t * 64 + key) * 64 + seg; vp = KCv + (size_t)(t * 64 + key) * 64 + seg; }
-    else { const u16* rowp = INP + (size_t)(seqrow0 + (kt_lo + t - ncache) * 64 + key) * LDI; kp = rowp + kcol + seg; vp = rowp + vcol + seg; }
+    if (t < ncache) { kp = KCk + (size_t)(t * 64 + key) * 64 + seg; vp = VTp + t * 64; }
+    else {
+      const u16* rowp = INP + (size_t)(seqrow0 + (kt_lo + t - ncache) * 64 + key) * LDI; kp = rowp + kcol + seg;
+      vp = lat ? VTp + 512 + (kt_lo + t - ncache) * 64 : rowp + vcol + seg;
+    }
   };
   { const u16 *kp, *vp; tile_ptrs(0, kp, vp); rk[0] = *(const u32x4*)kp; rk[1] = *(const u32x4*)(kp + 8); rv[0] = *(const u32x4*)vp; rv[1] = *(const u32x4*)(vp + 8); }
   for (int t = 0; t < ntiles; ++t) {
     __syncthreads();
     *(u32x4*)(sK + key * 72 + seg) = rk[0]; *(u32x4*)(sK + key * 72 + seg + 8) = rk[1];
-    {
+    if (lat) {
+      *(u32x4*)(sVt + key * 72 + seg) = rv[0]; *(u32x4*)(sVt + key * 72 + seg + 8) = rv[1];
+    } else {
       unsigned vv[8] = {rv[0].x, rv[0].y, rv[0].z, rv[0].w, rv[1].x, rv[1].y, rv[1].z, rv[1].w};
 #pragma unroll
       for (int e = 0; e < 8; ++e) { sVt[(seg + 2 * e) * 72 + key] = (u16)(vv[e] & 0xffffu); sVt[(seg + 2 * e + 1) * 72 + key] = (u16)(vv[e] >> 16); }
@@ -795,15 +833,17 @@
   {
     const int col = tid & 127;
     u16* UW = (u16*)(p->ws + WS_UW) + (size_t)(item * 2 + (tid >> 7)) * 8192 + col;
+    for (int rep = 0; rep < NREP(2); ++rep) {
     if (tid < 128) { if (col < 64) gdn_solve<0, false>(sL, sv + col, sbeta, sge, UW); else gdn_solve<0, true>(sL, sk + (col - 64), sbeta, sge, UW); }
     else { if (col < 64) gdn_solve<1, false>(sL + 4096, sv + col, sbeta + 64, sge + 64, UW); else gdn_solve<1, true>(sL + 4096, sk + (col - 64), sbeta + 64, sge + 64, UW); }
-  }
-  __syncthreads();
-}
-
-DI void gdn2_item(KP p, int l, int item, unsigned char* smem, bool dostore) {
-  u16* sW = (u16*)smem; u16* sQ = sW + 64 * 72; u16* sQK = sQ + 64 * 72; u16* sKT = sQK + 64 * 72; u16* sU = sKT + 64 * 72;
-  float* sg = (float*)(smem + 46080);
+    }
+  }
+  __syncthreads();
+}
+
+DI void gdn2_item(KP p, int l, int item, unsigned char* smem) {
+  u16* sW = (u16*)smem; u16* sKT = sW + 64 * 72; u16* sU = sKT + 64 * 72;
+  float* sg = (float*)(smem + 27648);
   const int tid = ltid(), lane = tid & 63, wave = tid >> 6, lq = lane & 15, quad = lane >> 4;
   int b, hd, dir; bool lat;
   if (item < 16) { lat = true; b = item >> 3; hd = (item >> 1) & 3; dir = item & 1; }
@@ -816,118 +856,137 @@
     for (int r = 0; r < 4; ++r)
       st[kt][r] = lat ? p->in[8][((size_t)(((b * 2 + l) * 2 + dir) * 4 + hd) * 64 + kt * 16 + quad * 4 + r) * 64 + wave * 16 + lq] : 0.f;
   const int lrow = tid >> 2, seg = (tid & 3) * 16;
-  u32x4 rW[2], rQ[2], rQK[2], rKT[2], rU[2]; float rg = 0.f;
-  const u16* UWb = (const u16*)(p->ws + WS_UW); const u16* QHb = (const u16*)(p->ws + WS_QHAT);
-  const u16* KTb = (const u16*)(p->ws + WS_KT); u16* QKb = (u16*)(p->ws + WS_QK);
+  struct GReg { u32x4 U[2], W[2], KT[2]; float g; };
+  GReg R0, R1;
+  u16* UWb = (u16*)(p->ws + WS_UW);
+  const u16* KTb = (const u16*)(p->ws + WS_KT);
   const float* GV = (const float*)(p->ws + WS_GVEC);
-  auto gload = [&](int n) {
+  auto gload = [&](int n, GReg& R) {
     const int cgi = dir == 0 ? cg0 + n : cg0 + nch - 1 - n;
     const size_t prob = (size_t)cgi * 4 + hd, pd = prob * 2 + dir;
     const u16* u = UWb + (pd * 64 + lrow) * 128 + seg;
-    rU[0] = *(const u32x4*)u; rU[1] = *(const u32x4*)(u + 8); rW[0] = *(const u32x4*)(u + 64); rW[1] = *(const u32x4*)(u + 72);
-    const u16* q = QHb + (prob * 64 + (dir ? 63 - lrow : lrow)) * 64 + seg;
-    rQ[0] = *(const u32x4*)q; rQ[1] = *(const u32x4*)(q + 8);
-    const u16* qk = QKb + (pd * 64 + lrow) * 64 + seg;
-    rQK[0] = *(const u32x4*)qk; rQK[1] = *(const u32x4*)(qk + 8);
+    R.U[0] = *(const u32x4*)u; R.U[1] = *(const u32x4*)(u + 8); R.W[0] = *(const u32x4*)(u + 64); R.W[1] = *(const u32x4*)(u + 72);
     const u16* kt = KTb + (prob * 64 + lrow) * 64 + (dir ? 48 - seg : seg);
     u32x4 a = *(const u32x4*)kt, bb = *(const u32x4*)(kt + 8);
-    if (dir) { rKT[0] = rev8(bb); rKT[1] = rev8(a); } else { rKT[0] = a; rKT[1] = bb; }
-    rg = GV[pd * 256 + (tid & 255)];
+    if (dir) { R.KT[0] = rev8(bb); R.KT[1] = rev8(a); } else { R.KT[0] = a; R.KT[1] = bb; }
+    R.g = GV[pd * 256 + (tid & 255)];
   };
-  gload(0);
-  for (int n = 0; n < nch; ++n) {
+  gload(0, R0); gload(1, R1);
+  auto step = [&](int n, GReg& R) {
     const int cgi = dir == 0 ? cg0 + n : cg0 + nch - 1 - n;
     const size_t pd = ((size_t)cgi * 4 + hd) * 2 + dir;
     __syncthreads();
-    *(u32x4*)(sW + lrow * 72 + seg) = rW[0]; *(u32x4*)(sW + lrow * 72 + seg + 8) = rW[1];
-    *(u32x4*)(sQ + lrow * 72 + seg) = rQ[0]; *(u32x4*)(sQ + lrow * 72 + seg + 8) = rQ[1];
-    *(u32x4*)(sQK + lrow * 72 + seg) = rQK[0]; *(u32x4*)(sQK + lrow * 72 + seg + 8) = rQK[1];
-    *(u32x4*)(sKT + lrow * 72 + seg) = rKT[0]; *(u32x4*)(sKT + lrow * 72 + seg + 8) = rKT[1];
-    *(u32x4*)(sU + lrow * 72 + seg) = rU[0]; *(u32x4*)(sU + lrow * 72 + seg + 8) = rU[1];
-    sg[tid] = rg;
+    *(u32x4*)(sW + lrow * 72 + seg) = R.W[0]; *(u32x4*)(sW + lrow * 72 + seg + 8) = R.W[1];
+    *(u32x4*)(sKT + lrow * 72 + seg) = R.KT[0]; *(u32x4*)(sKT + lrow * 72 + seg + 8) = R.KT[1];
+    *(u32x4*)(sU + lrow * 72 + seg) = R.U[0]; *(u32x4*)(sU + lrow * 72 + seg + 8) = R.U[1];
+    sg[tid] = R.g;
     __syncthreads();
-    if (n + 1 < nch) gload(n + 1);
+    if (n + 2 < nch) gload(n + 2, R);
+    u32x4* FR = (u32x4*)(UWb + pd * 8192);
     const float elast = sg[128];
     bf16x8 sB[2] = {pack8(st[0], st[1]), pack8(st[2], st[3])};
-    f32x4 vn[4], oo[4];
+    FR[(0 * 4 + wave) * 64 + lane] = __builtin_bit_cast(u32x4, sB[0]);
+    FR[(1 * 4 + wave) * 64 + lane] = __builtin_bit_cast(u32x4, sB[1]);
+    f32x4 vn[4];
 #pragma unroll
     for (int mt = 0; mt < 4; ++mt) {
-      f32x4 acc = {0.f, 0.f, 0.f, 0.f}, acq = {0.f, 0.f, 0.f, 0.f};
-#pragma unroll
-      for (int s2 = 0; s2 < 2; ++s2) {
-        acc = MFMA16(ldperm(sW + (mt * 16 + lq) * 72 + s2 * 32 + quad * 4), sB[s2], acc);
-        acq = MFMA16(ldperm(sQ + (mt * 16 + lq) * 72 + s2 * 32 + quad * 4), sB[s2], acq);
-      }
+      f32x4 acc = {0.f, 0.f, 0.f, 0.f};
+#pragma unroll
+      for (int s2 = 0; s2 < 2; ++s2) acc = MFMA16(ldperm(sW + (mt * 16 + lq) * 72 + s2 * 32 + quad * 4), sB[s2], acc);
+#pragma unroll
+      for (int r = 0; r < 4; ++r) vn[mt][r] = bf2f(sU[(mt * 16 + quad * 4 + r) * 72 + wave * 16 + lq]) - acc[r];
+    }
+    bf16x8 vB[2] = {pack8(vn[0], vn[1]), pack8(vn[2], vn[3])};
+    FR[512 + (0 * 4 + wave) * 64 + lane] = __builtin_bit_cast(u32x4, vB[0]);
+    FR[512 + (1 * 4 + wave) * 64 + lane] = __builtin_bit_cast(u32x4, vB[1]);
+#pragma unroll
+    for (int mt = 0; mt < 4; ++mt)
+#pragma unroll
+      for (int r = 0; r < 4; ++r) vn[mt][r] *= sg[64 + mt * 16 + quad * 4 + r];
+    bf16x8 vsB[2] = {pack8(vn[0], vn[1]), pack8(vn[2], vn[3])};
+#pragma unroll
+    for (int kt = 0; kt < 4; ++kt) {
+      f32x4 acc = {0.f, 0.f, 0.f, 0.f};
+#pragma unroll
+      for (int s2 = 0; s2 < 2; ++s2) acc = MFMA16(ldperm(sKT + (kt * 16 + lq) * 72 + s2 * 32 + quad * 4), vsB[s2], acc);
+#pragma unroll
+      for (int r = 0; r < 4; ++r) st[kt][r] = elast * st[kt][r] + acc[r];
+    }
+  };
+  for (int n = 0; n < nch; n += 2) { step(n, R0); step(n + 1, R1); }
+  if (!lat) {
+#pragma unroll
+    for (int kt = 0; kt < 4; ++kt)
+#pragma unroll
+      for (int r = 0; r < 4; ++r)
+        p->out[O_GDN + ((size_t)(((b * 2 + l) * 2 + dir) * 4 + hd) * 64 + kt * 16 + quad * 4 + r) * 64 + wave * 16 + lq] = st[kt][r];
+  }
+  __syncthreads();
+}
+
+DI void gdnfin_item(KP p, int l, int item, unsigned char* smem) {
+  u16* sQ = (u16*)smem; u16* sQK = sQ + 64 * 72;
+  float* so = (float*)(smem + 3 * 64 * 72 * 2);
+  float* seg_ = so + 64 * 65;
+  const int cgi = item >> 2, hd = item & 3;
+  const int tid = ltid(), lane = tid & 63, wave = tid >> 6, lq = lane & 15, quad = lane >> 4;
+  const int lrow = tid >> 2, seg = (tid & 3) * 16;
+  __syncthreads();
+  {
+    const u16* q = (const u16*)(p->ws + WS_QHAT) + ((size_t)item * 64 + lrow) * 64 + seg;
+    *(u32x4*)(sQ + lrow * 72 + seg) = *(const u32x4*)q; *(u32x4*)(sQ + lrow * 72 + seg + 8) = *(const u32x4*)(q + 8);
+#pragma unroll
+    for (int dir = 0; dir < 2; ++dir) {
+      const u16* qk = (const u16*)(p->ws + WS_QK) + ((size_t)(item * 2 + dir) * 64 + lrow) * 64 + seg;
+      *(u32x4*)(sQK + (dir * 64 + lrow) * 72 + seg) = *(const u32x4*)qk; *(u32x4*)(sQK + (dir * 64 + lrow) * 72 + seg + 8) = *(const u32x4*)(qk + 8);
+    }
+    if (tid < 128) seg_[tid] = ((const float*)(p->ws + WS_GVEC))[(size_t)(item * 2 + (tid >> 6)) * 256 + (tid & 63)];
+  }
+  __syncthreads();
+#pragma unroll
+  for (int dir = 0; dir < 2; ++dir) {
+    const u32x4* FR = (const u32x4*)((const u16*)(p->ws + WS_UW) + (size_t)(item * 2 + dir) * 8192);
+    bf16x8 sfr[2], vfr[2];
+#pragma unroll
+    for (int s2 = 0; s2 < 2; ++s2) {
+      sfr[s2] = __builtin_bit_cast(bf16x8, FR[(s2 * 4 + wave) * 64 + lane]);
+      vfr[s2] = __builtin_bit_cast(bf16x8, FR[512 + (s2 * 4 + wave) * 64 + lane]);
+    }
+#pragma unroll
+    for (int mt = 0; mt < 4; ++mt) {
+      f32x4 acc = {0.f, 0.f, 0.f, 0.f};
+      const int qrow = dir ? 63 - (mt * 16 + lq) : mt * 16 + lq;
+#pragma unroll
+      for (int s2 = 0; s2 < 2; ++s2) acc = MFMA16(ldperm(sQ + qrow * 72 + s2 * 32 + quad * 4), sfr[s2], acc);
+#pragma unroll
+      for (int r = 0; r < 4; ++r) acc[r] *= seg_[dir * 64 + mt * 16 + quad * 4 + r];
+#pragma unroll
+      for (int s2 = 0; s2 < 2; ++s2) acc = MFMA16(ldperm(sQK + (dir * 64 + mt * 16 + lq) * 72 + s2 * 32 + quad * 4), vfr[s2], acc);
 #pragma unroll
       for (int r = 0; r < 4; ++r) {
         const int c = mt * 16 + quad * 4 + r;
-        vn[mt][r] = bf2f(sU[c * 72 + wave * 16 + lq]) - acc[r];
-        oo[mt][r] = acq[r] * sg[c];
+        const int tk = dir ? 63 - c : c;
+        float* d = so + tk * 65 + wave * 16 + lq;
+        if (dir == 0) *d = acc[r]; else *d += acc[r];
       }
     }
-    bf16x8 vB[2] = {pack8(vn[0], vn[1]), pack8(vn[2], vn[3])};
-#pragma unroll
-    for (int mt = 0; mt < 4; ++mt) {
-#pragma unroll
-      for (int s2 = 0; s2 < 2; ++s2) oo[mt] = MFMA16(ldperm(sQK + (mt * 16 + lq) * 72 + s2 * 32 + quad * 4), vB[s2], oo[mt]);
-    }
-    f32x4 vs[4];
-#pragma unroll
-    for (int mt = 0; mt < 4; ++mt)
-#pragma unroll
-      for (int r = 0; r < 4; ++r) vs[mt][r] = vn[mt][r] * sg[64 + mt * 16 + quad * 4 + r];
-    bf16x8 vsB[2] = {pack8(vs[0], vs[1]), pack8(vs[2], vs[3])};
-#pragma unroll
-    for (int kt = 0; kt < 4; ++kt) {
-      f32x4 acc = {0.f, 0.f, 0.f, 0.f};
-#pragma unroll
-      for (int s2 = 0; s2 < 2; ++s2) acc = MFMA16(ldperm(sKT + (kt * 16 + lq) * 72 + s2 * 32 + quad * 4), vsB[s2], acc);
-#pragma unroll
-      for (int r = 0; r < 4; ++r) st[kt][r] = elast * st[kt][r] + acc[r];
-    }
-    u16* O = QKb + pd * 4096;
-    if (dostore) {
-#pragma unroll
-    for (int mt = 0; mt < 4; ++mt)
-#pragma unroll
-      for (int r = 0; r < 4; ++r) O[(mt * 16 + quad * 4 + r) * 64 + wave * 16 + lq] = f2bf(oo[mt][r]);
-    }
-  }
-  if (!lat && dostore) {
-#pragma unroll
-    for (int kt = 0; kt < 4; ++kt)
-#pragma unroll
-      for (int r = 0; r < 4; ++r)
-        p->out[O_GDN + ((size_t)(((b * 2 + l) * 2 + dir) * 4 + hd) * 64 + kt * 16 + quad * 4 + r) * 64 + wave * 16 + lq] = st[kt][r];
-  }
-  __syncthreads();
-}
-
-DI void gdnfin_item(KP p, int l, int item) {
-  const int cgi = item >> 2, hd = item & 3;
-  const int lane = ltid() & 63, wave = ltid() >> 6;
-  const u16* Of = (const u16*)(p->ws + WS_QK) + (size_t)(item * 2 + 0) * 4096;
-  const u16* Ob = (const u16*)(p->ws + WS_QK) + (size_t)(item * 2 + 1) * 4096;
+    __syncthreads();
+  }
   const float gn = p->in[28][l * 64 + lane];
-  float ov[16], zv[16];
-#pragma unroll
-  for (int q = 0; q < 16; ++q) {
-    const int c = wave * 16 + q;
-    ov[q] = bf2f(Of[c * 64 + lane]) + bf2f(Ob[(63 - c) * 64 + lane]);
-    zv[q] = bf2f(((const u16*)(p->ws + WS_INPROJ))[((size_t)cgi * 64 + c) * LDI + C_GZ + hd * 64 + lane]);
-  }
+  float zv[16];
+#pragma unroll
+  for (int q = 0; q < 16; ++q)
+    zv[q] = bf2f(((const u16*)(p->ws + WS_INPROJ))[((size_t)cgi * 64 + wave * 16 + q) * LDI + C_GZ + hd * 64 + lane]);
 #pragma unroll
   for (int q = 0; q < 16; ++q) {
     const int c = wave * 16 + q;
     const size_t row = (size_t)cgi * 64 + c;
-    float o = ov[q];
+    float o = so[c * 65 + lane];
     float ss = wave_sum(o * o);
-    float z = zv[q];
-    float y = o * rsqrtf(ss * (1.f / 64.f) + 1e-6f) * gn * siluf_(z);
+    float y = o * rsqrtf(ss * (1.f / 64.f) + 1e-6f) * gn * siluf_(zv[q]);
     ((u16*)(p->ws + WS_BRANCH))[row * 1024 + 512 + hd * 64 + lane] = f2bf(y);
   }
 }
-
 
 #define XB_TMO      128
 #define XB_XCNT(j)  (256  + 64 * (j))
@@ -1021,11 +1080,11 @@
       const int l = (ph - 1) / 10, sub = (ph - 1) % 10;
       switch (sub) {
         case 0:
-          for (int it = B; it < 4096 + (l ? CONV_ITEMS : 0); it += G) { for (int rep = 0; rep < NREP(0); ++rep) { if (it < 4096) norm_item<0>(p, l, it); else convert_item(p, l, it - 4096, smem); } }
+          for (int it = B; it < 2048 + (l ? CONV_ITEMS : 0); it += G) { if (it < 2048) norm_item<0>(p, l, it); else convert_item(p, l, it - 2048, smem); }
           break;
         case 1: FOR_TILES(128, 21, 8, 7, inproj_item(p, mt, nt, smem)); break;
         case 2:
-          for (int it = B; it < 1024 + 512 + 64 + 4096; it += G) {
+          for (int it = B; it < 1024 + 512 + 64 + 2048; it += G) {
             if (it < 1024) { for (int rep = 0; rep < NREP(4); ++rep) gdn1_item(p, l, it, smem); }
             else if (it < 1536) { for (int rep = 0; rep < NREP(5); ++rep) lru_item<false>(p, l, it - 1024, smem); }
             else if (it < 1600) { if (PHON(6)) kvc_item(p, l, it - 1536); }
@@ -1040,18 +1099,18 @@
             __syncthreads();
             const int it = s_item;
             if (it >= 16 + 256 + 256 + 256 + 512 + 512) break;
-            if (it < 16) { for (int rep = 0; rep < NREP(7); ++rep) gdn2_item(p, l, it, smem, rep == NREP(7) - 1); }
+            if (it < 16) gdn2_item(p, l, it, smem);
             else if (it < 272) { for (int rep = 0; rep < NREP(8); ++rep) attn_item(p, l, it - 16, smem); }
-            else if (it < 528) { for (int rep = 0; rep < NREP(6); ++rep) gdn2_item(p, l, it - 272 + 16, smem, rep == NREP(6) - 1); }
+            else if (it < 528) gdn2_item(p, l, it - 272 + 16, smem);
             else if (it < 784) { for (int rep = 0; rep < NREP(8); ++rep) attn_item(p, l, it - 528 + 256, smem); }
             else if (it < 1296) { for (int rep = 0; rep < NREP(9); ++rep) lru_item<true>(p, l, it - 784, smem); }
             else for (int rep = 0; rep < NREP(8); ++rep) attn_item(p, l, it - 1296 + 512, smem);
           }
         } break;
-        case 4: for (int it = B; it < 1024; it += G) for (int rep = 0; rep < NREP(0); ++rep) gdnfin_item(p, l, it); break;
+        case 4: for (int it = B; it < 1024; it += G) gdnfin_item(p, l, it, smem); break;
         case 5: FOR_TILES(128, 8, 8, 8, merge_item(p, l, mt, nt, smem)); break;
         case 6: FOR_TILES(128, 8, 8, 8, wout_item(p, l, mt, nt, smem)); break;
-        case 7: for (int it = B; it < 4096; it += G) for (int rep = 0; rep < NREP(0); ++rep) norm_item<1>(p, l, it); break;
+        case 7: for (int it = B; it < 2048; it += G) norm_item<1>(p, l, it); break;
         case 8: FOR_TILES(128, 32, 8, 8, w1_item(p, mt, nt, smem)); break;
         case 9: FOR_TILES(128, 8, 8, 8, w2_item(p, l, mt, nt, smem)); break;
       }
```

Result: faster. 2.688 ms (-2.3%).
